# Optimization experiments

Hardware: AMD Instinct MI355X
Metric: run time of the kernel (lower is better)

Reference implementation:

```python
"""Hybrid interleaved diffusion / flow-matching backbone over latent tokens with a context prefix.

Inputs: x (BATCH, SEQ, D_MODEL) noisy latent tokens on a grid of width GRID_W (row = t // GRID_W,
column = t % GRID_W); c (BATCH, D_MODEL) per-sample conditioning; ctx (BATCH, CTX_LEN, D_MODEL)
context tokens; c_ctx (D_MODEL,) learned context modulation vector; per-layer weights.
Output: latent stream (BATCH, SEQ, D_MODEL).
Layer i uses token mixer i % 3 (0: windowed GQA with sinks, 1: Fourier mixing, 2: chunked gMLP
spatial gating) and is always followed by a SwiGLU FFN. Every sub-layer: pre-RMSNorm, adaLN
shift/scale/gate from SiLU(c) (latent) or SiLU(c_ctx) (context) through the same per-layer map.
Context tokens pass through the same weights and read only context tokens.
"""
import jax, jax.numpy as jnp
from jax import lax

D_MODEL = 2048
BATCH = 2
SEQ = 8192
DEPTH = 4

CTX_LEN = 256
GRID_W = 64
N_MIXERS = 3
EPS = 1e-6
N_HEADS = 16
N_KV_HEADS = 4
HEAD_DIM = D_MODEL // N_HEADS
KV_GROUP = N_HEADS // N_KV_HEADS
HQ = N_HEADS * HEAD_DIM
HKV = N_KV_HEADS * HEAD_DIM
WINDOW = 128
BLOCK = 128
ROPE_BASE = 10000.0
N_FOURIER_GROUPS = 8
FOURIER_GROUP_DIM = D_MODEL // N_FOURIER_GROUPS
SGU_CHUNK = 128
SGU_HALF = 3 * D_MODEL
N_SGU_GROUPS = 8
SGU_GROUP_DIM = SGU_HALF // N_SGU_GROUPS
D_FF = -(-8 * D_MODEL // (3 * 256)) * 256
N_ATTN_LAYERS = (DEPTH + N_MIXERS - 1) // N_MIXERS
N_FOURIER_LAYERS = (DEPTH + N_MIXERS - 2) // N_MIXERS
N_SGU_LAYERS = (DEPTH + N_MIXERS - 3) // N_MIXERS


def rms_norm(x, g):
    xf = x.astype(jnp.float32)
    y = xf * lax.rsqrt(jnp.mean(xf * xf, axis=-1, keepdims=True) + EPS)
    return (y * g.astype(jnp.float32)).astype(x.dtype)


def ada_params(cond, w, b):
    m = jax.nn.silu(cond) @ w + b
    return m.reshape(cond.shape[0], 6, 1, D_MODEL)


def modulated_norm(t, g, shift, scale):
    return rms_norm(t, g) * (1 + scale) + shift


def swiglu(h, w_gate, w_up, w_down):
    return (jax.nn.silu(h @ w_gate) * (h @ w_up)) @ w_down


def axial_rope_tables(n_rows, dtype):
    row, col = jnp.meshgrid(jnp.arange(n_rows), jnp.arange(GRID_W), indexing='ij')
    n_freq = HEAD_DIM // 4
    inv_freq = ROPE_BASE ** (-jnp.arange(n_freq, dtype=jnp.float32) / n_freq)
    ang = jnp.concatenate([row.reshape(-1, 1).astype(jnp.float32) * inv_freq,
                           col.reshape(-1, 1).astype(jnp.float32) * inv_freq], axis=-1)
    ang = jnp.concatenate([ang, ang], axis=-1)
    return jnp.cos(ang).astype(dtype), jnp.sin(ang).astype(dtype)


def apply_rope(t, cos, sin):
    t1, t2 = jnp.split(t, 2, axis=-1)
    rot = jnp.concatenate([-t2, t1], axis=-1)
    return t * cos[None, :, None, :] + rot * sin[None, :, None, :]


def windowed_gqa_mixer(hx, hc, w_qkv, w_o, q_g, k_g, sink, cos, sin, need_ctx):
    B, n, _ = hx.shape
    L = hc.shape[1]
    nb = n // BLOCK
    scale = HEAD_DIM ** -0.5
    neg = jnp.finfo(jnp.float32).min
    qkv = hx @ w_qkv
    q = rms_norm(qkv[..., :HQ].reshape(B, n, N_HEADS, HEAD_DIM), q_g)
    k = rms_norm(qkv[..., HQ:HQ + HKV].reshape(B, n, N_KV_HEADS, HEAD_DIM), k_g)
    v = qkv[..., HQ + HKV:].reshape(B, n, N_KV_HEADS, HEAD_DIM)
    q = apply_rope(q, cos, sin)
    k = apply_rope(k, cos, sin)
    kv_c = hc @ w_qkv[:, HQ:]
    kc = rms_norm(kv_c[..., :HKV].reshape(B, L, N_KV_HEADS, HEAD_DIM), k_g)
    vc = kv_c[..., HKV:].reshape(B, L, N_KV_HEADS, HEAD_DIM)
    sink_f = sink.astype(jnp.float32).reshape(N_KV_HEADS, KV_GROUP)

    qb = q.reshape(B, nb, BLOCK, N_KV_HEADS, KV_GROUP, HEAD_DIM)

    def band(t):
        tp = jnp.pad(t, ((0, 0), (BLOCK, BLOCK), (0, 0), (0, 0)))
        tp = tp.reshape(B, nb + 2, BLOCK, N_KV_HEADS, HEAD_DIM)
        return jnp.concatenate([tp[:, :-2], tp[:, 1:-1], tp[:, 2:]], axis=2)

    kw, vw = band(k), band(v)
    s_loc = jnp.einsum('bnqhgd,bnkhd->bhgnqk', qb, kw).astype(jnp.float32) * scale
    s_ctx = jnp.einsum('bnqhgd,bchd->bhgnqc', qb, kc).astype(jnp.float32) * scale
    blk = jnp.arange(nb)[:, None, None] * BLOCK
    qpos = blk + jnp.arange(BLOCK)[None, :, None]
    kpos = blk - BLOCK + jnp.arange(3 * BLOCK)[None, None, :]
    valid = (jnp.abs(kpos - qpos) <= WINDOW) & (kpos >= 0) & (kpos < n)
    s_loc = jnp.where(valid, s_loc, neg)
    sink_col = jnp.broadcast_to(sink_f[None, :, :, None, None, None], s_ctx.shape[:-1] + (1,))
    p = jax.nn.softmax(jnp.concatenate([sink_col, s_ctx, s_loc], axis=-1), axis=-1).astype(v.dtype)
    ox = (jnp.einsum('bhgnqc,bchd->bnqhgd', p[..., 1:1 + L], vc)
          + jnp.einsum('bhgnqk,bnkhd->bnqhgd', p[..., 1 + L:], vw))
    ox = ox.reshape(B, n, HQ) @ w_o
    if not need_ctx:
        return ox, None
    qc = rms_norm((hc @ w_qkv[:, :HQ]).reshape(B, L, N_KV_HEADS, KV_GROUP, HEAD_DIM), q_g)
    s_c = jnp.einsum('blhgd,bmhd->bhglm', qc, kc).astype(jnp.float32) * scale
    sink_c = jnp.broadcast_to(sink_f[None, :, :, None, None], s_c.shape[:-1] + (1,))
    pc = jax.nn.softmax(jnp.concatenate([sink_c, s_c], axis=-1), axis=-1).astype(vc.dtype)
    oc = jnp.einsum('bhglm,bmhd->blhgd', pc[..., 1:], vc).reshape(B, L, HQ) @ w_o
    return ox, oc


def fourier_mixer(h, w_f):
    B, n, _ = h.shape
    hg = h.astype(jnp.float32).reshape(B, n, N_FOURIER_GROUPS, FOURIER_GROUP_DIM)
    y = jnp.fft.fft2(hg, axes=(1, 3), norm='ortho').real.astype(h.dtype)
    return y.reshape(B, n, D_MODEL) @ w_f


def sgu_mixer(h, w_in, g_v, w_s, b_s, w_out):
    B, n, _ = h.shape
    z = jax.nn.gelu(h @ w_in, approximate=False)
    u, v = jnp.split(z, 2, axis=-1)
    v = rms_norm(v, g_v)
    vc = v.reshape(B, n // SGU_CHUNK, SGU_CHUNK, N_SGU_GROUPS, SGU_GROUP_DIM)
    s = jnp.einsum('gpq,bcqgd->bcpgd', w_s, vc) + b_s.T[:, :, None]
    return (u * s.reshape(B, n, SGU_HALF)) @ w_out


def setup_inputs(seed: int = 0) -> dict:
    key = jax.random.key(seed)
    ks = jax.random.split(key, 21)
    D = D_MODEL

    def nrm(k, shape, s):
        return jax.random.normal(k, shape, jnp.float32) * s

    return {
        'x': nrm(ks[0], (BATCH, SEQ, D), 1.0),
        'c': nrm(ks[1], (BATCH, D), 1.0),
        'ctx': nrm(ks[2], (BATCH, CTX_LEN, D), 1.0),
        'c_ctx': nrm(ks[3], (D,), 1.0),
        'w_ada': nrm(ks[4], (DEPTH, D, 6 * D), 0.5 * D ** -0.5),
        'b_ada': nrm(ks[5], (DEPTH, 6 * D), 0.01),
        'norm_g': 1.0 + nrm(ks[6], (DEPTH, 2, D), 0.02),
        'w_ffn_gate': nrm(ks[7], (DEPTH, D, D_FF), D ** -0.5),
        'w_ffn_up': nrm(ks[8], (DEPTH, D, D_FF), D ** -0.5),
        'w_ffn_down': nrm(ks[9], (DEPTH, D_FF, D), D_FF ** -0.5),
        'w_attn_qkv': nrm(ks[10], (N_ATTN_LAYERS, D, HQ + 2 * HKV), D ** -0.5),
        'w_attn_o': nrm(ks[11], (N_ATTN_LAYERS, HQ, D), HQ ** -0.5),
        'attn_q_g': 1.0 + nrm(ks[12], (N_ATTN_LAYERS, HEAD_DIM), 0.02),
        'attn_k_g': 1.0 + nrm(ks[13], (N_ATTN_LAYERS, HEAD_DIM), 0.02),
        'attn_sink': nrm(ks[14], (N_ATTN_LAYERS, N_HEADS), 0.5),
        'w_fourier': nrm(ks[15], (N_FOURIER_LAYERS, D, D), D ** -0.5),
        'w_sgu_in': nrm(ks[16], (N_SGU_LAYERS, D, 2 * SGU_HALF), D ** -0.5),
        'sgu_v_g': 1.0 + nrm(ks[17], (N_SGU_LAYERS, SGU_HALF), 0.02),
        'w_sgu_spatial': nrm(ks[18], (N_SGU_LAYERS, N_SGU_GROUPS, SGU_CHUNK, SGU_CHUNK), SGU_CHUNK ** -0.5),
        'b_sgu_spatial': 1.0 + nrm(ks[19], (N_SGU_LAYERS, N_SGU_GROUPS, SGU_CHUNK), 0.02),
        'w_sgu_out': nrm(ks[20], (N_SGU_LAYERS, SGU_HALF, D), SGU_HALF ** -0.5),
    }


def reference(x, c, ctx, c_ctx, w_ada, b_ada, norm_g, w_ffn_gate, w_ffn_up, w_ffn_down,
              w_attn_qkv, w_attn_o, attn_q_g, attn_k_g, attn_sink, w_fourier,
              w_sgu_in, sgu_v_g, w_sgu_spatial, b_sgu_spatial, w_sgu_out):
    n = x.shape[1]
    n_rows = n // GRID_W
    cos, sin = axial_rope_tables(n_rows, x.dtype)
    for i in range(DEPTH):
        kind = i % N_MIXERS
        j = i // N_MIXERS
        need_ctx = i < DEPTH - 1
        ctx_in = need_ctx or kind == 0
        mx = ada_params(c, w_ada[i], b_ada[i])
        hx = modulated_norm(x, norm_g[i, 0], mx[:, 0], mx[:, 1])
        if ctx_in:
            mc = ada_params(c_ctx[None], w_ada[i], b_ada[i])
            hc = modulated_norm(ctx, norm_g[i, 0], mc[:, 0], mc[:, 1])
        if kind == 0:
            ox, oc = windowed_gqa_mixer(hx, hc, w_attn_qkv[j], w_attn_o[j], attn_q_g[j],
                                        attn_k_g[j], attn_sink[j], cos, sin, need_ctx)
        elif kind == 1:
            ox = fourier_mixer(hx, w_fourier[j])
            oc = fourier_mixer(hc, w_fourier[j]) if need_ctx else None
        else:
            ox = sgu_mixer(hx, w_sgu_in[j], sgu_v_g[j], w_sgu_spatial[j], b_sgu_spatial[j], w_sgu_out[j])
            oc = (sgu_mixer(hc, w_sgu_in[j], sgu_v_g[j], w_sgu_spatial[j], b_sgu_spatial[j], w_sgu_out[j])
                  if need_ctx else None)
        x = x + mx[:, 2] * ox
        hx2 = modulated_norm(x, norm_g[i, 1], mx[:, 3], mx[:, 4])
        x = x + mx[:, 5] * swiglu(hx2, w_ffn_gate[i], w_ffn_up[i], w_ffn_down[i])
        if need_ctx:
            ctx = ctx + mc[:, 2] * oc
            hc2 = modulated_norm(ctx, norm_g[i, 1], mc[:, 3], mc[:, 4])
            ctx = ctx + mc[:, 5] * swiglu(hc2, w_ffn_gate[i], w_ffn_up[i], w_ffn_down[i])
    return x
```

## Files before the change

### kernel.hip

```cpp
#include <hip/hip_runtime.h>
#include <cstdio>
#include <cstdint>

#ifndef MK_PER_PHASE
#define MK_PER_PHASE 0
#endif

constexpr int D = 2048, NBATCH = 2, SEQ = 8192, CTXL = 256, DEPTH = 4;
constexpr int ML = NBATCH * SEQ, MC = NBATCH * CTXL, MT = ML + MC;
constexpr int NH = 16, NKV = 4, HD = 128, HQ = 2048, HKV = 512, NQKV = HQ + 2 * HKV;
constexpr int DFF = 5632, SGH = 6144, SGG = 768, NADA = 6 * D;
constexpr float EPS = 1e-6f;

constexpr size_t MiB = 1u << 20;
constexpr size_t WS_CTL = 0, CTL_ZERO_BYTES = 2 * MiB;
constexpr size_t WS_MX = 2 * MiB;
constexpr size_t WS_ROPE = 3 * MiB;
constexpr size_t WS_DC2 = 7 * MiB;
constexpr size_t WS_FC = WS_DC2 + 512 * 1024;
constexpr size_t WS_WGU = 8 * MiB;
constexpr size_t WS_WDN = WS_WGU + 4 * 44 * MiB;
constexpr size_t WS_WQKV = WS_WDN + 4 * 22 * MiB;
constexpr size_t WS_WO = WS_WQKV + 2 * 12 * MiB;
constexpr size_t WS_WF = WS_WO + 2 * 8 * MiB;
constexpr size_t WS_WSI = WS_WF + 8 * MiB;
constexpr size_t WS_WSO = WS_WSI + 48 * MiB;
constexpr size_t WS_XR = WS_WSO + 24 * MiB;
constexpr size_t WS_H = WS_XR + 132 * MiB;
constexpr size_t WS_AR = WS_H + 66 * MiB;
constexpr size_t AR_QKV = 0, AR_AO = 99 * MiB;
constexpr size_t AR_G = 0;
constexpr size_t AR_Z = 0;
constexpr size_t AR_XT = 0, AR_XTC = 128 * MiB, AR_F = 182 * MiB, AR_Y = 438 * MiB;
constexpr size_t WS_END = WS_AR + 504 * MiB;
constexpr int CW_TMO = 0;
constexpr int CW_BAR = 4096;
constexpr int CW_SSQ = 16384;
static_assert((CW_SSQ + MT) * 4 <= (int)CTL_ZERO_BYTES, "ctl");

#define GAS __attribute__((address_space(1)))
#define LAS __attribute__((address_space(3)))
typedef unsigned short bf16;
typedef unsigned short bf16_t;
typedef short bf16x8 __attribute__((ext_vector_type(8)));
typedef short s16x4 __attribute__((ext_vector_type(4)));
typedef float f32x4 __attribute__((ext_vector_type(4)));
typedef float f32x2 __attribute__((ext_vector_type(2)));
typedef float f32x16 __attribute__((ext_vector_type(16)));
typedef unsigned u32x4 __attribute__((ext_vector_type(4)));
typedef unsigned u32x2 __attribute__((ext_vector_type(2)));

__device__ __forceinline__ unsigned cvt_pk_bf16(float lo, float hi) { unsigned r; asm volatile("v_cvt_pk_bf16_f32 %0, %1, %2" : "=v"(r) : "v"(lo), "v"(hi)); return r; }
__device__ __forceinline__ float bf2f(unsigned short b) { return __uint_as_float(((unsigned)b) << 16); }

namespace pg8 {
#define PG8_LAS __attribute__((address_space(3)))
constexpr int BM = 256, BK = 64, HALF = 128, HTB = HALF * BK * 2, STAGE_BYTES = 8 * HTB, NXCD = 8, WGM = 8;
__host__ __device__ __forceinline__ int lds_byte(int r, int c) { const int st = (r >> 4) * 2 + (c >> 5), rr = r & 15, cc = c & 31, ob = rr * 64 + cc * 2; return st * 1024 + (ob ^ (((ob >> 9) & 1) << 5)); }
__host__ __device__ __forceinline__ void stage_rc(int b, int& R, int& C) { const int st = b / 1024, sb = b % 1024, swz = sb ^ (((sb >> 9) & 1) << 5); R = (st >> 1) * 16 + swz / 64; C = (st & 1) * 32 + (swz % 64) / 2; }
__host__ __device__ __forceinline__ int perm32(int rho) { const int n = rho >> 4, i = rho & 15; return 8 * (i >> 2) + 4 * n + (i & 3); }

struct Unit { const char* a; const char* b; long o; int pm, pn; };
struct Gemm { int lda, ldb, K; };

__device__ __forceinline__ void tile_of(int L, int nM, int nN, int& pm, int& pn) {
    const int nwg = nM * nN; int wgid = L;
    { const int q = nwg / NXCD, r = nwg % NXCD, xcd = wgid % NXCD, off = wgid / NXCD; wgid = (xcd < r ? xcd * (q + 1) : r * (q + 1) + (xcd - r) * q) + off; }
    const int nig = WGM * nN, gid = wgid / nig, fm = gid * WGM, gsz = (nM - fm) < WGM ? (nM - fm) : WGM;
    pm = fm + ((wgid % nig) % gsz); pn = (wgid % nig) / gsz;
}

__device__ __forceinline__ f32x2 gelu_pk(f32x2 v) {
    const f32x2 av = __builtin_elementwise_abs(v), d = av * 0.2316418882f + 1.0f;
    f32x2 t; t.x = __builtin_amdgcn_rcpf(d.x); t.y = __builtin_amdgcn_rcpf(d.y);
    f32x2 q = t * 0.5307027145f + (-0.7265760135f); q = q * t + 0.7107068705f; q = q * t + (-0.142248368f); q = q * t + 0.127414796f; q = q * t;
    const f32x2 s = (v * v) * (-0.72134752044f);
    f32x2 e; e.x = __builtin_amdgcn_exp2f(s.x); e.y = __builtin_amdgcn_exp2f(s.y);
    const f32x2 m = v * (q * e), r = v - m;
    f32x2 o; o.x = v.x < 0.f ? m.x : r.x; o.y = v.y < 0.f ? m.y : r.y; return o;
}

template <class Epi, class Sched, bool ALIGN_EPI = true, bool SP2 = true>
__device__ __forceinline__ void gemm_phase(PG8_LAS unsigned char* lds, const Gemm g, const Sched& S, const Epi& E) {
    int tid = threadIdx.x; asm volatile("" : "+v"(tid));
    const int wid = __builtin_amdgcn_readfirstlane(tid >> 6), lane = tid & 63, wr = wid >> 2, wc = wid & 3, fr = lane & 15, fq = lane >> 4;
    const int K = g.K, nt = K / BK;
    unsigned voffA[2], voffB[2];
#pragma unroll
    for (int i = 0; i < 2; ++i) { int R, C; stage_rc(tid * 16 + i * 8192, R, C); const int Rb = Epi::PERM ? ((R & ~31) + perm32(R & 31)) : R;
        voffA[i] = (unsigned)(R * g.lda + C) * 2u; voffB[i] = (unsigned)(Rb * g.ldb + C) * 2u; }
    const size_t kstep = (size_t)(BK * 2);
    const size_t hstepA = (size_t)HALF * g.lda * 2, hstepB = (size_t)HALF * g.ldb * 2;
    const unsigned ldsw = (unsigned)wid * 1024u;
    const int aoff = lds_byte(wr * 64 + fr, fq * 8), boff = lds_byte(wc * 32 + fr, fq * 8);
#define PG8_SA(b, h) (((b) * 2 + (h)) * HTB)
#define PG8_SB(b, h) ((4 + (b) * 2 + (h)) * HTB)
#define PG8_STAGE(bufoff, gbase, voff) do { _Pragma("unroll") for (int _i = 0; _i < 2; ++_i) \
        __builtin_amdgcn_global_load_lds((const unsigned*)((const char*)(gbase) + (voff)[_i]), (PG8_LAS unsigned*)(lds + (bufoff) + ldsw + _i * 8192), 16, 0, 0); } while (0)
#define PG8_LDA(dst, b, h) do { _Pragma("unroll") for (int m = 0; m < 4; ++m) _Pragma("unroll") for (int k = 0; k < 2; ++k) dst[m][k] = *(const PG8_LAS bf16x8*)(lds + PG8_SA(b, h) + aoff + m * 2048 + k * 1024); } while (0)
#define PG8_LDB(dst, b, h) do { _Pragma("unroll") for (int n = 0; n < 2; ++n) _Pragma("unroll") for (int k = 0; k < 2; ++k) dst[n][k] = *(const PG8_LAS bf16x8*)(lds + PG8_SB(b, h) + boff + n * 2048 + k * 1024); } while (0)
#define PG8_MMA(ai, bj, At, Bt) do { __builtin_amdgcn_s_setprio(1); _Pragma("unroll") for (int m = 0; m < 4; ++m) _Pragma("unroll") for (int n = 0; n < 2; ++n) _Pragma("unroll") for (int k = 0; k < 2; ++k) \
        acc[ai][bj][m][n] = __builtin_amdgcn_mfma_f32_16x16x32_bf16(Bt[n][k], At[m][k], acc[ai][bj][m][n], 0, 0, 0); __builtin_amdgcn_s_setprio(0); } while (0)
#define PG8_WAIT_V(n) asm volatile("s_waitcnt vmcnt(" #n ")" ::: "memory")
#define PG8_WAIT_L(n) asm volatile("s_waitcnt lgkmcnt(" #n ")" ::: "memory")
#define PG8_BAR __builtin_amdgcn_s_barrier()
#define PG8_SCHED __builtin_amdgcn_sched_barrier(0)
    Unit cur, nxt; int ui = 0;
    if (!S.next(0, cur)) return;
    f32x4 acc[2][2][4][2];
#pragma unroll
    for (int a = 0; a < 2; ++a)
#pragma unroll
        for (int b = 0; b < 2; ++b)
#pragma unroll
            for (int m = 0; m < 4; ++m)
#pragma unroll
                for (int n = 0; n < 2; ++n) acc[a][b][m][n] = (f32x4){0.f, 0.f, 0.f, 0.f};
    bf16x8 At[4][2], B0[2][2], B1[2][2];
    const char* cA = cur.a; const char* cB = cur.b;
    if constexpr (SP2) {
        PG8_STAGE(PG8_SB(0, 0), cB, voffB); PG8_STAGE(PG8_SB(0, 1), cB + hstepB, voffB); PG8_STAGE(PG8_SA(0, 0), cA, voffA); PG8_STAGE(PG8_SA(0, 1), cA + hstepA, voffA);
        if (wr == 1) PG8_BAR;
        PG8_WAIT_V(2); PG8_BAR;
        PG8_STAGE(PG8_SB(1, 0), cB + kstep, voffB); PG8_STAGE(PG8_SA(1, 0), cA + kstep, voffA); PG8_STAGE(PG8_SB(1, 1), cB + hstepB + kstep, voffB);
        PG8_WAIT_V(6); PG8_BAR;
    } else {
        PG8_STAGE(PG8_SB(0, 0), cB, voffB); PG8_STAGE(PG8_SA(0, 0), cA, voffA); PG8_STAGE(PG8_SB(0, 1), cB + hstepB, voffB); PG8_STAGE(PG8_SA(0, 1), cA + hstepA, voffA);
        if (wr == 1) PG8_BAR;
        PG8_WAIT_V(4); PG8_BAR;
        PG8_STAGE(PG8_SB(1, 0), cB + kstep, voffB); PG8_STAGE(PG8_SA(1, 0), cA + kstep, voffA); PG8_STAGE(PG8_SB(1, 1), cB + hstepB + kstep, voffB);
        PG8_WAIT_V(6); PG8_BAR;
    }
    for (;;) {
        const bool has_next = S.next(ui + 1, nxt);
        const char* nA = has_next ? nxt.a : cA; const char* nB = has_next ? nxt.b : cB;
        for (int t = 0; t < nt; t += 2) {
            const bool last = (t == nt - 2);
            const char* a1 = cA + (size_t)(t + 1) * kstep;
            const char* a2 = last ? nA : cA + (size_t)(t + 2) * kstep; const char* b2 = last ? nB : cB + (size_t)(t + 2) * kstep;
            const char* a3 = a2 + kstep; const char* b3 = b2 + kstep;
            if constexpr (SP2) {
            PG8_LDB(B0, 0, 0); PG8_LDB(B1, 0, 1); PG8_SCHED; PG8_LDA(At, 0, 0); PG8_STAGE(PG8_SA(1, 1), a1 + hstepA, voffA);
            PG8_WAIT_V(8); PG8_WAIT_L(0); PG8_BAR; PG8_MMA(0, 0, At, B0); PG8_MMA(0, 1, At, B1); PG8_BAR; PG8_SCHED;
            PG8_LDA(At, 0, 1); PG8_STAGE(PG8_SB(0, 0), b2, voffB); PG8_STAGE(PG8_SB(0, 1), b2 + hstepB, voffB); PG8_STAGE(PG8_SA(0, 0), a2, voffA);
            PG8_WAIT_V(8); PG8_WAIT_L(0); PG8_BAR; PG8_MMA(1, 0, At, B0); PG8_MMA(1, 1, At, B1); PG8_BAR; PG8_SCHED;
            PG8_LDB(B0, 1, 0); PG8_LDB(B1, 1, 1); PG8_SCHED; PG8_LDA(At, 1, 0); PG8_STAGE(PG8_SA(0, 1), a2 + hstepA, voffA);
            PG8_WAIT_V(8); PG8_WAIT_L(0); PG8_BAR; PG8_MMA(0, 0, At, B0); PG8_MMA(0, 1, At, B1); PG8_BAR; PG8_SCHED;
            PG8_LDA(At, 1, 1); PG8_STAGE(PG8_SB(1, 0), b3, voffB); PG8_STAGE(PG8_SB(1, 1), b3 + hstepB, voffB); PG8_STAGE(PG8_SA(1, 0), a3, voffA);
            PG8_WAIT_V(8); PG8_WAIT_L(0); PG8_BAR; PG8_MMA(1, 0, At, B0); PG8_MMA(1, 1, At, B1); PG8_BAR; PG8_SCHED;
            } else {
            PG8_LDB(B0, 0, 0); PG8_SCHED; PG8_LDA(At, 0, 0); PG8_STAGE(PG8_SA(1, 1), a1 + hstepA, voffA);
            PG8_WAIT_L(8); PG8_BAR; PG8_WAIT_L(0); PG8_MMA(0, 0, At, B0); PG8_BAR; PG8_SCHED;
            PG8_LDB(B1, 0, 1); PG8_STAGE(PG8_SB(0, 0), b2, voffB);
            PG8_BAR; PG8_WAIT_L(0); PG8_MMA(0, 1, At, B1); PG8_BAR;
            PG8_LDA(At, 0, 1); PG8_STAGE(PG8_SA(0, 0), a2, voffA);
            PG8_BAR; PG8_WAIT_L(0); PG8_MMA(1, 0, At, B0); PG8_BAR; PG8_SCHED;
            PG8_STAGE(PG8_SB(0, 1), b2 + hstepB, voffB);
            PG8_WAIT_V(6); PG8_BAR; PG8_MMA(1, 1, At, B1); PG8_BAR;
            PG8_LDB(B0, 1, 0); PG8_SCHED; PG8_LDA(At, 1, 0); PG8_STAGE(PG8_SA(0, 1), a2 + hstepA, voffA);
            PG8_WAIT_L(8); PG8_BAR; PG8_WAIT_L(0); PG8_MMA(0, 0, At, B0); PG8_BAR; PG8_SCHED;
            PG8_LDB(B1, 1, 1); PG8_STAGE(PG8_SB(1, 0), b3, voffB);
            PG8_BAR; PG8_WAIT_L(0); PG8_MMA(0, 1, At, B1); PG8_BAR;
            PG8_LDA(At, 1, 1); PG8_STAGE(PG8_SA(1, 0), a3, voffA);
            PG8_BAR; PG8_WAIT_L(0); PG8_MMA(1, 0, At, B0); PG8_BAR; PG8_SCHED;
            PG8_STAGE(PG8_SB(1, 1), b3 + hstepB, voffB);
            PG8_WAIT_V(6); PG8_BAR; PG8_MMA(1, 1, At, B1); PG8_BAR;
            }
        }
        if constexpr (ALIGN_EPI) { if (wr == 0) PG8_BAR; }
        E(acc, cur, wr, wc, fr, fq);
        if (!has_next) break;
#pragma unroll
        for (int a = 0; a < 2; ++a)
#pragma unroll
            for (int b = 0; b < 2; ++b)
#pragma unroll
                for (int m = 0; m < 4; ++m)
#pragma unroll
                    for (int n = 0; n < 2; ++n) acc[a][b][m][n] = (f32x4){0.f, 0.f, 0.f, 0.f};
        cur = nxt; cA = nA; cB = nB; ++ui;
        if constexpr (ALIGN_EPI) { if (wr == 1) PG8_BAR; }
    }
    PG8_WAIT_V(0);
    if constexpr (!ALIGN_EPI) { if (wr == 0) PG8_BAR; }
    PG8_BAR;
#undef PG8_SA
#undef PG8_SB
#undef PG8_STAGE
#undef PG8_LDA
#undef PG8_LDB
#undef PG8_MMA
#undef PG8_WAIT_V
#undef PG8_WAIT_L
#undef PG8_BAR
#undef PG8_SCHED
}
}
namespace pg8 {
__device__ __forceinline__ int bsel_of(int pm) { return pm < 32 ? 0 : (pm < 64 ? 1 : 2); }

template <int ACT, bool SSQ> struct EpiBf16 {
    static constexpr bool PERM = true;
    bf16_t* O; int ldc; float* ssq; int ssq_pn0;
    __device__ __forceinline__ void operator()(const f32x4 (&acc)[2][2][4][2], const Unit& u, int wr, int wc, int fr, int fq) const {
        bf16_t* base = O + u.o + (size_t)(wr * 64 + fr) * ldc + wc * 32 + 8 * fq;
        const bool do_ssq = SSQ && (u.pn >= ssq_pn0);
#pragma unroll
        for (int ai = 0; ai < 2; ++ai)
#pragma unroll
            for (int m = 0; m < 4; ++m) { bf16_t* rowp = base + (size_t)(ai * HALF + m * 16) * ldc; float s = 0.f;
#pragma unroll
                for (int bj = 0; bj < 2; ++bj) { f32x4 v0 = acc[ai][bj][m][0], v1 = acc[ai][bj][m][1];
                    if (ACT == 1) { f32x2 a = gelu_pk((f32x2){v0[0], v0[1]}), b = gelu_pk((f32x2){v0[2], v0[3]}), c = gelu_pk((f32x2){v1[0], v1[1]}), d = gelu_pk((f32x2){v1[2], v1[3]});
                        v0 = (f32x4){a.x, a.y, b.x, b.y}; v1 = (f32x4){c.x, c.y, d.x, d.y}; }
                    if (SSQ) s += (v0[0] * v0[0] + v0[1] * v0[1]) + (v0[2] * v0[2] + v0[3] * v0[3]) + (v1[0] * v1[0] + v1[1] * v1[1]) + (v1[2] * v1[2] + v1[3] * v1[3]);
                    u32x4 w; w.x = cvt_pk_bf16(v0[0], v0[1]); w.y = cvt_pk_bf16(v0[2], v0[3]); w.z = cvt_pk_bf16(v1[0], v1[1]); w.w = cvt_pk_bf16(v1[2], v1[3]);
                    *(u32x4*)(rowp + bj * HALF) = w; }
                if (SSQ) { if (do_ssq) { s += __shfl_xor(s, 16); s += __shfl_xor(s, 32);
                    if (fq == 0) atomicAdd(ssq + u.pm * BM + ai * HALF + wr * 64 + m * 16 + fr, s); } }
            }
    }
};

struct EpiRes {
    static constexpr bool PERM = false;
    const float* rin; float* rout; const float* gmx; const float* gb;
    __device__ __forceinline__ void operator()(const f32x4 (&acc)[2][2][4][2], const Unit& u, int wr, int wc, int fr, int fq) const {
        const int bs = bsel_of(u.pm); const int col0 = u.pn * BM + wc * 32 + 4 * fq;
        f32x4 gv[2][2];
#pragma unroll
        for (int bj = 0; bj < 2; ++bj)
#pragma unroll
            for (int n = 0; n < 2; ++n) gv[bj][n] = *(const f32x4*)(gmx + bs * NADA + col0 + bj * HALF + n * 16) + *(const f32x4*)(gb + col0 + bj * HALF + n * 16);
#pragma unroll
        for (int ai = 0; ai < 2; ++ai)
#pragma unroll
            for (int m = 0; m < 4; ++m) { const size_t off = (size_t)(u.pm * BM + ai * HALF + wr * 64 + m * 16 + fr) * D + col0;
#pragma unroll
                for (int bj = 0; bj < 2; ++bj)
#pragma unroll
                    for (int n = 0; n < 2; ++n) { const f32x4 x = *(const f32x4*)(rin + off + bj * HALF + n * 16); *(f32x4*)(rout + off + bj * HALF + n * 16) = x + gv[bj][n] * acc[ai][bj][m][n]; }
                if (m & 1) asm volatile("" ::: "memory"); }
    }
};

struct EpiSwiGLU {
    static constexpr bool PERM = true;
    bf16_t* G; int ldg;
    __device__ __forceinline__ void operator()(const f32x4 (&acc)[2][2][4][2], const Unit& u, int wr, int wc, int fr, int fq) const {
        bf16_t* base = G + u.o + (size_t)(wr * 64 + fr) * ldg + wc * 16 + 4 * fq;
#pragma unroll
        for (int ai = 0; ai < 2; ++ai)
#pragma unroll
            for (int m = 0; m < 4; ++m) { bf16_t* rowp = base + (size_t)(ai * HALF + m * 16) * ldg;
#pragma unroll
                for (int bj = 0; bj < 2; ++bj) { const f32x4 g = acc[ai][bj][m][0], up = acc[ai][bj][m][1]; f32x4 o;
#pragma unroll
                    for (int e = 0; e < 4; ++e) { const float sg = __builtin_amdgcn_rcpf(1.f + __builtin_amdgcn_exp2f(-1.4426950408889634f * g[e])); o[e] = g[e] * sg * up[e]; }
                    u32x2 w; w.x = cvt_pk_bf16(o[0], o[1]); w.y = cvt_pk_bf16(o[2], o[3]);
                    *(u32x2*)(rowp + bj * 64) = w; } }
    }
};

struct SchedRC {
    const char* A; const char* B; size_t atile, btile; long ldo; int ow, nM, nN, G, c;
    __device__ __forceinline__ bool next(int i, Unit& u) const {
        const long L = (long)i * G + c; if (L >= (long)nM * nN) return false;
        int pm, pn; tile_of((int)L, nM, nN, pm, pn);
        u.a = A + (size_t)pm * atile; u.b = B + (size_t)pn * btile; u.o = (long)pm * BM * ldo + (long)pn * ow; u.pm = pm; u.pn = pn; return true;
    }
};
__device__ __forceinline__ SchedRC make_rc(const bf16_t* A, int lda, const bf16_t* B, int ldb, int nM, int nN, long ldo, int ow, int G, int c) {
    SchedRC s; s.A = (const char*)A; s.B = (const char*)B; s.atile = (size_t)BM * lda * 2; s.btile = (size_t)BM * ldb * 2; s.ldo = ldo; s.ow = ow; s.nM = nM; s.nN = nN; s.G = G; s.c = c; return s;
}
}
typedef GAS unsigned gu32;
#define RLX_AGENT __ATOMIC_RELAXED, __HIP_MEMORY_SCOPE_AGENT
#define XB_TMO      128
#define XB_XCNT(j)  (256  + 64 * (j))
#define XB_XSUB(j)  (1280 + 64 * (j))
#define XB_XGEN(j)  (2304 + 64 * (j))
#define XB_TOP      3328
#define XB_TOPGEN   3392
#define XCD_BAR_WORDS 3456
#define XB_SPIN_CAP (1u << 18)
__device__ __forceinline__ unsigned xb_ld(unsigned* p)              { return __hip_atomic_load(p, __ATOMIC_RELAXED, __HIP_MEMORY_SCOPE_AGENT); }
__device__ __forceinline__ unsigned xb_add(unsigned* p, unsigned v) { return __hip_atomic_fetch_add(p, v, __ATOMIC_RELAXED, __HIP_MEMORY_SCOPE_AGENT); }
__device__ __forceinline__ unsigned xb_xcc_id() { return (unsigned)__builtin_amdgcn_s_getreg((3 << 11) | 20) & 0xFu; }
#define XB_SPIN(cond, bar) do { unsigned _sp = 0; while (cond) { __builtin_amdgcn_s_sleep(1); \
    if ((++_sp & 255u) == 0u) { if (xb_ld(&(bar)[XB_TMO])) break; if (_sp > XB_SPIN_CAP) { atomicAdd(&(bar)[XB_TMO], 1u); break; } } } } while (0)
struct XcdBarrier { unsigned* bar; unsigned x; volatile LAS unsigned* st; };
__device__ __forceinline__ XcdBarrier xcd_barrier_post(unsigned* bar, volatile LAS unsigned* st) {
    XcdBarrier b; b.bar = bar; b.x = xb_xcc_id(); b.st = st;
    if (threadIdx.x == 0) (void)xb_add(&bar[XB_XCNT(b.x)], 1u);
    return b;
}
__device__ __forceinline__ void xcd_barrier_complete(unsigned* bar, unsigned x, unsigned& nloc, unsigned& nx) {
    const unsigned G = gridDim.x * gridDim.y * gridDim.z;
    unsigned sum, cnt, mine, sp = 0u;
    for (;;) {
        sum = 0u; cnt = 0u; mine = 0u;
#pragma unroll
        for (unsigned j = 0; j < 16; ++j) { const unsigned c = xb_ld(&bar[XB_XCNT(j)]); sum += c; cnt += (c > 0u) ? 1u : 0u; mine = (j == x) ? c : mine; }
        if (sum == G) break;
        __builtin_amdgcn_s_sleep(1);
        if ((++sp & 255u) == 0u) { if (xb_ld(&bar[XB_TMO])) break; if (sp > XB_SPIN_CAP) { atomicAdd(&bar[XB_TMO], 1u); break; } }
    }
    nloc = mine > 0u ? mine : 1u; nx = cnt > 0u ? cnt : 1u;
}
__device__ __forceinline__ void xcd_barrier(const XcdBarrier& b) {
    asm volatile("s_waitcnt vmcnt(0)" ::: "memory");
    __syncthreads();
    if (threadIdx.x == 0) {
        unsigned* bar = b.bar;
        __builtin_amdgcn_s_waitcnt(0);
        unsigned nloc = b.st[0], nx = b.st[1];
        if (nloc == 0u) { xcd_barrier_complete(bar, b.x, nloc, nx); b.st[0] = nloc; b.st[1] = nx; }
        const unsigned old = xb_add(&bar[XB_XSUB(b.x)], 1u);
        const unsigned gen = old / nloc;
        if (old + 1u == (gen + 1u) * nloc) {
            __builtin_amdgcn_fence(__ATOMIC_RELEASE, "agent");
            asm volatile("s_waitcnt vmcnt(0)" ::: "memory");
            const unsigned og = xb_add(&bar[XB_TOP], 1u);
            const unsigned tg = og / nx;
            if (og + 1u == (tg + 1u) * nx) xb_add(&bar[XB_TOPGEN], 1u);
            else XB_SPIN(xb_ld(&bar[XB_TOPGEN]) == tg, bar);
            __builtin_amdgcn_fence(__ATOMIC_ACQUIRE, "agent");
            xb_add(&bar[XB_XGEN(b.x)], 1u);
            asm volatile("s_waitcnt vmcnt(0)" ::: "memory");
        } else {
            XB_SPIN(xb_ld(&bar[XB_XGEN(b.x)]) == gen, bar);
            __builtin_amdgcn_fence(__ATOMIC_ACQUIRE, "agent");
            asm volatile("s_waitcnt vmcnt(0)" ::: "memory");
        }
    }
    __syncthreads();
}
#define LDS_WAIT() asm volatile("s_waitcnt lgkmcnt(0)" ::: "memory")
#define VM_WAIT() asm volatile("s_waitcnt vmcnt(0)" ::: "memory")
__device__ __forceinline__ float wave_sum(float v) {
#pragma unroll
    for (int o = 1; o < 64; o <<= 1) v += __shfl_xor(v, o);
    return v;
}
__device__ __forceinline__ float silu_f(float x) { return x / (1.f + __expf(-x)); }

__device__ __forceinline__ void modnorm_phase(const float* xlat, const float* xctx, float* xr_out, bf16* H, const float* g, const float* mxl, const float* bl,
                                              int which, int nrows, int gw, int NGW, int lane) {
    asm volatile("" : "+v"(lane));
    int cur_bs = -1; f32x4 gs[8], sh[8];
    const int csh = (which * 3) * D, csc = (which * 3 + 1) * D;
    for (int row = gw; row < nrows; row += NGW) {
        const int bs = row < SEQ ? 0 : (row < ML ? 1 : 2);
        if (bs != cur_bs) {
#pragma unroll
            for (int j = 0; j < 8; ++j) { const int col = 4 * lane + 256 * j;
                const f32x4 gg = *(const f32x4*)(g + col);
                const f32x4 sc = *(const f32x4*)(mxl + bs * NADA + csc + col) + *(const f32x4*)(bl + csc + col);
                sh[j] = *(const f32x4*)(mxl + bs * NADA + csh + col) + *(const f32x4*)(bl + csh + col);
                gs[j] = gg * (sc + 1.0f); }
            cur_bs = bs;
        }
        const float* src = row < ML ? xlat + (size_t)row * D : xctx + (size_t)(row - ML) * D;
        f32x4 v[8]; float s = 0.f;
#pragma unroll
        for (int j = 0; j < 8; ++j) { v[j] = *(const f32x4*)(src + 4 * lane + 256 * j); s += (v[j].x * v[j].x + v[j].y * v[j].y) + (v[j].z * v[j].z + v[j].w * v[j].w); }
        const float r = 1.0f / sqrtf(wave_sum(s) * (1.0f / D) + EPS);
        bf16* hrow = H + (size_t)row * D;
#pragma unroll
        for (int j = 0; j < 8; ++j) { const f32x4 o = v[j] * r * gs[j] + sh[j]; u32x2 w; w.x = cvt_pk_bf16(o.x, o.y); w.y = cvt_pk_bf16(o.z, o.w);
            *(u32x2*)(hrow + 4 * lane + 256 * j) = w; }
        if (xr_out) {
#pragma unroll
            for (int j = 0; j < 8; ++j) *(f32x4*)(xr_out + (size_t)row * D + 4 * lane + 256 * j) = v[j];
        }
    }
}

__device__ __forceinline__ void qknorm_rope_phase(bf16* QKV, const float* qg, const float* kg, const f32x2* rope, int nrows, int gw, int NGW, int lane) {
    asm volatile("" : "+v"(lane));
    const int hl = lane >> 4, dl = (lane & 15) * 8;
    for (int row = gw; row < nrows; row += NGW) {
        bf16* rp = QKV + (size_t)row * NQKV;
        const bool lat = row < ML; const int t = row & (SEQ - 1);
#pragma unroll
        for (int it = 0; it < 5; ++it) {
            const int head = it * 4 + hl; bf16* p = rp + head * HD + dl;
            const u32x4 raw = *(const u32x4*)p; float v[8];
#pragma unroll
            for (int e = 0; e < 4; ++e) { v[2 * e] = __uint_as_float(raw[e] << 16); v[2 * e + 1] = __uint_as_float(raw[e] & 0xffff0000u); }
            float s = 0.f;
#pragma unroll
            for (int e = 0; e < 8; ++e) s += v[e] * v[e];
            s += __shfl_xor(s, 1); s += __shfl_xor(s, 2); s += __shfl_xor(s, 4); s += __shfl_xor(s, 8);
            const float r = 1.0f / sqrtf(s * (1.0f / HD) + EPS);
            const float* gp = (it < 4 ? qg : kg) + dl;
            const f32x4 g0 = *(const f32x4*)gp, g1 = *(const f32x4*)(gp + 4);
#pragma unroll
            for (int e = 0; e < 4; ++e) { v[e] *= r * g0[e]; v[4 + e] *= r * g1[e]; }
            float o[8];
            if (lat) {
                const f32x2* cs = rope + (size_t)t * 64 + (dl & 63);
#pragma unroll
                for (int e = 0; e < 8; ++e) { const float pr = __shfl_xor(v[e], 8); const f32x2 c = cs[e]; o[e] = v[e] * c.x + ((lane & 8) ? pr : -pr) * c.y; }
            } else {
#pragma unroll
                for (int e = 0; e < 8; ++e) o[e] = v[e];
            }
            u32x4 w; w.x = cvt_pk_bf16(o[0], o[1]); w.y = cvt_pk_bf16(o[2], o[3]); w.z = cvt_pk_bf16(o[4], o[5]); w.w = cvt_pk_bf16(o[6], o[7]);
            *(u32x4*)p = w;
        }
    }
}

__device__ __forceinline__ int dst_row_map(int n, int mode) { return mode == 0 ? n : ((n >> 2) * 8 + (n & 3) + (mode == 2 ? 4 : 0)); }
__device__ __forceinline__ void transpose_item(const float* W, int K, int N, bf16* WT, int mode, LAS float* scr, int item, int lane) {
    const int nblk = N / 32, kb = item / nblk, nb = item % nblk, k0 = 64 * kb, n0 = 32 * nb;
    const int lr = lane >> 3, lc = (lane & 7) * 4;
    f32x4 t[8];
#pragma unroll
    for (int i = 0; i < 8; ++i) t[i] = *(const f32x4*)(W + (size_t)(k0 + 8 * i + lr) * N + n0 + lc);
#pragma unroll
    for (int i = 0; i < 8; ++i) { LAS float* s = scr + (8 * i + lr) * 33 + lc; s[0] = t[i].x; s[1] = t[i].y; s[2] = t[i].z; s[3] = t[i].w; }
    LDS_WAIT(); asm volatile("" ::: "memory");
    const int c = lane & 7;
#pragma unroll
    for (int j = 0; j < 4; ++j) { const int n = (lane >> 3) + 8 * j; const LAS float* s = scr + (8 * c) * 33 + n;
        u32x4 o; o.x = cvt_pk_bf16(s[0 * 33], s[1 * 33]); o.y = cvt_pk_bf16(s[2 * 33], s[3 * 33]); o.z = cvt_pk_bf16(s[4 * 33], s[5 * 33]); o.w = cvt_pk_bf16(s[6 * 33], s[7 * 33]);
        *(u32x4*)(WT + (size_t)dst_row_map(n0 + n, mode) * K + k0 + 8 * c) = o; }
    LDS_WAIT(); asm volatile("" ::: "memory");
}
struct TrJob { const float* W; bf16* WT; int K, N, mode, nitems; };
struct KArgs { const float* in[21]; float* out; unsigned char* ws; int ph_lo, ph_hi; };
enum { I_X = 0, I_C, I_CTX, I_CCTX, I_WADA, I_BADA, I_NORMG, I_WG, I_WU, I_WD, I_WQKV, I_WO, I_QG, I_KG, I_SINK, I_WF, I_WSI, I_SVG, I_WSS, I_BSS, I_WSOUT };
constexpr int CW_QUEUE = 64;
constexpr int TR_FFN = 5632, TR_TOTAL = 98304, IT_F = 16384, IT_DC = 256, IT_FC = 256, IT_ROPE = 1024, IT_TOTAL = TR_TOTAL + IT_F + IT_DC + IT_FC + IT_ROPE;
constexpr float F_SCALE_LAT = 0.00069053396600248786f;
constexpr float F_SCALE_CTX = 0.00390625f;

__device__ __forceinline__ void prologue_item(const KArgs& a, int r, LAS float* scr, int lane) {
    unsigned char* ws = a.ws;
    if (r < TR_TOTAL) {
        if (r < 12 * TR_FFN) { const int kind = r / (4 * TR_FFN), l = (r / TR_FFN) & 3, it = r % TR_FFN;
            if (kind == 0)      transpose_item(a.in[I_WG] + (size_t)l * D * DFF, D, DFF, (bf16*)(ws + WS_WGU + (size_t)l * 44 * MiB), 1, scr, it, lane);
            else if (kind == 1) transpose_item(a.in[I_WU] + (size_t)l * D * DFF, D, DFF, (bf16*)(ws + WS_WGU + (size_t)l * 44 * MiB), 2, scr, it, lane);
            else                transpose_item(a.in[I_WD] + (size_t)l * DFF * D, DFF, D, (bf16*)(ws + WS_WDN + (size_t)l * 22 * MiB), 0, scr, it, lane);
            return; }
        r -= 12 * TR_FFN;
        if (r < 6144) { const int j = r / 3072; transpose_item(a.in[I_WQKV] + (size_t)j * D * NQKV, D, NQKV, (bf16*)(ws + WS_WQKV + (size_t)j * 12 * MiB), 0, scr, r % 3072, lane); return; }
        r -= 6144;
        if (r < 4096) { const int j = r / 2048; transpose_item(a.in[I_WO] + (size_t)j * HQ * D, HQ, D, (bf16*)(ws + WS_WO + (size_t)j * 8 * MiB), 0, scr, r % 2048, lane); return; }
        r -= 4096;
        if (r < 2048) { transpose_item(a.in[I_WF], D, D, (bf16*)(ws + WS_WF), 0, scr, r, lane); return; }
        r -= 2048;
        if (r < 12288) { transpose_item(a.in[I_WSI], D, 2 * SGH, (bf16*)(ws + WS_WSI), 0, scr, r, lane); return; }
        r -= 12288;
        transpose_item(a.in[I_WSOUT], SGH, D, (bf16*)(ws + WS_WSO), 0, scr, r, lane); return;
    }
    r -= TR_TOTAL;
    if (r < IT_F) {
        const int k = r >> 1, reim = r & 1; bf16* dst = (bf16*)(ws + WS_AR + AR_F) + (size_t)k * 16384 + reim * 8192;
        for (int it = 0; it < 16; ++it) { const int t0 = it * 512 + lane * 8; float v[8];
#pragma unroll
            for (int e = 0; e < 8; ++e) { const int idx = ((k * (t0 + e)) + reim * 2048) & 8191; v[e] = F_SCALE_LAT * __builtin_amdgcn_cosf((float)idx * (1.0f / 8192.0f)); }
            u32x4 w; w.x = cvt_pk_bf16(v[0], v[1]); w.y = cvt_pk_bf16(v[2], v[3]); w.z = cvt_pk_bf16(v[4], v[5]); w.w = cvt_pk_bf16(v[6], v[7]);
            *(u32x4*)(dst + t0) = w; }
        return; }
    r -= IT_F;
    if (r < IT_DC) {
        const int e0 = r * 512 + lane * 8, row = e0 >> 8, c0 = e0 & 255, m = row & 255, reim = row >> 8; float v[8];
#pragma unroll
        for (int e = 0; e < 8; ++e) { const float fr = (float)((m * (c0 + e)) & 255) * (1.0f / 256.0f); v[e] = reim ? __builtin_amdgcn_sinf(fr) : __builtin_amdgcn_cosf(fr); }
        u32x4 w; w.x = cvt_pk_bf16(v[0], v[1]); w.y = cvt_pk_bf16(v[2], v[3]); w.z = cvt_pk_bf16(v[4], v[5]); w.w = cvt_pk_bf16(v[6], v[7]);
        *(u32x4*)((bf16*)(ws + WS_DC2) + e0) = w; return; }
    r -= IT_DC;
    if (r < IT_FC) {
        const int e0 = r * 512 + lane * 8, k = e0 >> 9, c0 = e0 & 511, reim = c0 >> 8, l0 = c0 & 255; float v[8];
#pragma unroll
        for (int e = 0; e < 8; ++e) { const int idx = ((k * (l0 + e)) + reim * 64) & 255; v[e] = F_SCALE_CTX * __builtin_amdgcn_cosf((float)idx * (1.0f / 256.0f)); }
        u32x4 w; w.x = cvt_pk_bf16(v[0], v[1]); w.y = cvt_pk_bf16(v[2], v[3]); w.z = cvt_pk_bf16(v[4], v[5]); w.w = cvt_pk_bf16(v[6], v[7]);
        *(u32x4*)((bf16*)(ws + WS_FC) + e0) = w; return; }
    r -= IT_FC;
    {
        f32x2* dst = (f32x2*)(ws + WS_ROPE) + (size_t)r * 512 + lane * 8;
#pragma unroll
        for (int e = 0; e < 8; ++e) { const int idx = r * 512 + lane * 8 + e, t = idx >> 6, f = idx & 63;
            const float inv = __builtin_amdgcn_exp2f(-(float)(f & 31) * (13.287712379549449f / 32.0f));
            const float ang = (float)(f < 32 ? (t >> 6) : (t & 63)) * inv, rev = ang * 0.15915494309189535f;
            dst[e] = (f32x2){__builtin_amdgcn_cosf(rev), __builtin_amdgcn_sinf(rev)}; }
    }
}

__device__ __forceinline__ void prologue_phase(const KArgs& a, LAS unsigned char* lds, gu32* ctl, int tid, int lane, int wave) {
    asm volatile("" : "+v"(tid), "+v"(lane));
    if (blockIdx.x < 192) {
        const int l = blockIdx.x / 48, jb = blockIdx.x % 48;
        LAS float* sl = (LAS float*)lds;
        LAS float* part = (LAS float*)(lds + 24576);
        for (int i = tid; i < 3 * D; i += 512) { const int r = i / D, k = i % D; const float cv = r < 2 ? a.in[I_C][r * D + k] : a.in[I_CCTX][k]; sl[i] = silu_f(cv); }
        __syncthreads();
        const float* wp = a.in[I_WADA] + ((size_t)l * D + wave * 256) * NADA + jb * 256 + 4 * lane;
        f32x4 a0 = {0.f, 0.f, 0.f, 0.f}, a1 = a0, a2 = a0;
        for (int k = 0; k < 256; k += 8) { f32x4 w[8];
#pragma unroll
            for (int e = 0; e < 8; ++e) w[e] = *(const f32x4*)(wp + (size_t)(k + e) * NADA);
#pragma unroll
            for (int e = 0; e < 8; ++e) { const int kk = wave * 256 + k + e; a0 += w[e] * sl[kk]; a1 += w[e] * sl[D + kk]; a2 += w[e] * sl[2 * D + kk]; } }
        *(LAS f32x4*)(part + (wave * 3 + 0) * 256 + 4 * lane) = a0; *(LAS f32x4*)(part + (wave * 3 + 1) * 256 + 4 * lane) = a1; *(LAS f32x4*)(part + (wave * 3 + 2) * 256 + 4 * lane) = a2;
        __syncthreads();
        for (int i = tid; i < 768; i += 512) { const int r = i >> 8, j = i & 255; float s = 0.f;
#pragma unroll
            for (int w = 0; w < 8; ++w) s += part[(w * 3 + r) * 256 + j];
            ((float*)(a.ws + WS_MX))[((size_t)l * 3 + r) * NADA + jb * 256 + j] = s; }
        __syncthreads();
    }
    LAS float* scr = (LAS float*)(lds + wave * 16384);
    for (;;) {
        unsigned base = 0; if (lane == 0) base = __hip_atomic_fetch_add((unsigned*)(ctl + CW_QUEUE), 8u, RLX_AGENT);
        base = (unsigned)__builtin_amdgcn_readfirstlane((int)base);
        if (base >= (unsigned)IT_TOTAL) break;
        for (int i = 0; i < 8; ++i) { const int it = (int)base + i; if (it < IT_TOTAL) prologue_item(a, it, scr, lane); }
    }
}
namespace attn {
constexpr float SCALE = 0.08838834764831845f;
constexpr float THR = 8.f;
constexpr int SHM_K = 64 * 128 * 2, SHM_V = 64 * 128 * 2;
constexpr int OFF_V = 0, OFF_K = 2 * SHM_V, OFF_WS = 2 * SHM_V + 2 * SHM_K, LDS_BYTES = OFF_WS + 8 * 64 * 4;
#define KSWZ(row, colB) ((row) * 256 + ((colB) ^ (((row) & 7) << 4)))
#define SBAR() __builtin_amdgcn_sched_barrier(0)
__device__ __forceinline__ int v_st(int k, int c) { const int kk = (k & ~0xC) | ((k & 4) << 1) | ((k & 8) >> 1); return ((kk >> 3) * 4 + (c >> 5)) * 512 + ((kk & 7) * 32 + (c & 31)) * 2; }
__device__ __forceinline__ int v_rd_base(int lane) { return ((lane & 3) << 3) | (((lane >> 2) & 3) << 6) | (((lane >> 4) & 1) << 5) | (((lane >> 5) & 1) << 8); }
__device__ __forceinline__ int crow(int r, int hi) { return (r & 3) + 8 * (r >> 2) + 4 * hi; }
__device__ __forceinline__ void mask_tile(f32x16& p0, f32x16& p1, int dq, unsigned W) {
    const float NEG = -__builtin_inff();
#pragma unroll
    for (int r = 0; r < 16; ++r) { const int c = (r & 3) + 8 * (r >> 2);
        if ((unsigned)(dq - c) >= W) p0[r] = NEG;
        if ((unsigned)(dq - c - 32) >= W) p1[r] = NEG; }
}
__device__ __forceinline__ void partialSM(f32x16& p0, f32x16& p1, float& m_reg, float& mn, float& alpha) {
    float pmax = p0[0];
#pragma unroll
    for (int r = 1; r < 16; ++r) pmax = fmaxf(pmax, p0[r]);
#pragma unroll
    for (int r = 0; r < 16; ++r) pmax = fmaxf(pmax, p1[r]);
    { auto rr = __builtin_amdgcn_permlane32_swap(__float_as_uint(pmax), __float_as_uint(pmax), false, false);
      pmax = fmaxf(__uint_as_float(rr[0]), __uint_as_float(rr[1])); }
    constexpr float C2 = 1.4426950408889634f * SCALE;
    if (__builtin_expect(__all((pmax - m_reg) * SCALE <= THR), 1)) { mn = m_reg; alpha = 1.f; }
    else { mn = fmaxf(m_reg, pmax); alpha = __builtin_amdgcn_exp2f((m_reg - mn) * C2); m_reg = mn; }
    const float mnL = -mn * C2;
#pragma unroll
    for (int r = 0; r < 16; ++r) p0[r] = fmaf(p0[r], C2, mnL);
#pragma unroll
    for (int r = 0; r < 16; ++r) p1[r] = fmaf(p1[r], C2, mnL);
#pragma unroll
    for (int r = 0; r < 16; ++r) p0[r] = __builtin_amdgcn_exp2f(p0[r]);
}
__device__ __forceinline__ void finishSM(f32x16& p0, f32x16& p1, float alpha, float& l_reg, bf16x8& pa0, bf16x8& pa1, bf16x8& pa2, bf16x8& pa3) {
#pragma unroll
    for (int r = 0; r < 16; ++r) p1[r] = __builtin_amdgcn_exp2f(p1[r]);
    float ps = 0;
#pragma unroll
    for (int r = 0; r < 16; ++r) ps += p0[r];
#pragma unroll
    for (int r = 0; r < 16; ++r) ps += p1[r];
    { auto rr = __builtin_amdgcn_permlane32_swap(__float_as_uint(ps), __float_as_uint(ps), false, false);
      ps = __uint_as_float(rr[0]) + __uint_as_float(rr[1]); }
    l_reg = l_reg * alpha + ps;
#define PK4(P, B_, OUT) do { unsigned a0 = cvt_pk_bf16(P[B_+0], P[B_+1]), a1 = cvt_pk_bf16(P[B_+2], P[B_+3]);                          \
        unsigned b0 = cvt_pk_bf16(P[B_+4], P[B_+5]), b1 = cvt_pk_bf16(P[B_+6], P[B_+7]);                                             \
        auto r0 = __builtin_amdgcn_permlane32_swap(a0, b0, false, false); auto r1 = __builtin_amdgcn_permlane32_swap(a1, b1, false, false); \
        u32x4 w = {r0[0], r1[0], r0[1], r1[1]}; OUT = *reinterpret_cast<bf16x8*>(&w); } while (0)
    PK4(p0, 0, pa0); PK4(p0, 8, pa1); PK4(p1, 0, pa2); PK4(p1, 8, pa3);
#undef PK4
}
template <int KB>
__device__ __forceinline__ void qkt(f32x16& p0, f32x16& p1, const char* K_lds, int r32, int hi, const bf16x8* qr) {
    p0 = f32x16{}; p1 = f32x16{};
    const char* kb[4];
#pragma unroll
    for (int dd = 0; dd < 4; ++dd) kb[dd] = K_lds + KB * SHM_K + KSWZ(r32, (dd * 16 + hi * 8) * 2);
#pragma unroll
    for (int d0 = 0; d0 < 8; ++d0) { const char* a = kb[d0 & 3] + (d0 >> 2) * 128;
        bf16x8 b0 = *reinterpret_cast<const bf16x8*>(a);
        bf16x8 b1 = *reinterpret_cast<const bf16x8*>(a + 32 * 256);
        p0 = __builtin_amdgcn_mfma_f32_32x32x16_bf16(b0, qr[d0], p0, 0, 0, 0);
        p1 = __builtin_amdgcn_mfma_f32_32x32x16_bf16(b1, qr[d0], p1, 0, 0, 0); }
}
#define TRRD(dst, off) asm volatile("ds_read_b64_tr_b16 %0, %1 offset:%2" : "=&v"(dst) : "v"(vb0), "i"(off) : "memory")
#define PV_D0(oacc, vbuf, d0, pa0, pa1, pa2, pa3) do { s16x4 l0, l1, l2, l3, h0, h1, h2, h3; constexpr int b_ = (vbuf) + (d0) * 512; \
        TRRD(l0, b_); TRRD(h0, b_ + 2048); TRRD(l1, b_ + 4096); TRRD(h1, b_ + 6144); TRRD(l2, b_ + 8192); TRRD(h2, b_ + 10240); TRRD(l3, b_ + 12288); TRRD(h3, b_ + 14336); \
        asm volatile("s_waitcnt lgkmcnt(0)" ::: "memory"); SBAR(); \
        oacc = __builtin_amdgcn_mfma_f32_32x32x16_bf16(pa0, (bf16x8){l0[0], l0[1], l0[2], l0[3], h0[0], h0[1], h0[2], h0[3]}, oacc, 0, 0, 0);   \
        oacc = __builtin_amdgcn_mfma_f32_32x32x16_bf16(pa1, (bf16x8){l1[0], l1[1], l1[2], l1[3], h1[0], h1[1], h1[2], h1[3]}, oacc, 0, 0, 0);   \
        oacc = __builtin_amdgcn_mfma_f32_32x32x16_bf16(pa2, (bf16x8){l2[0], l2[1], l2[2], l2[3], h2[0], h2[1], h2[2], h2[3]}, oacc, 0, 0, 0);   \
        oacc = __builtin_amdgcn_mfma_f32_32x32x16_bf16(pa3, (bf16x8){l3[0], l3[1], l3[2], l3[3], h3[0], h3[1], h3[2], h3[3]}, oacc, 0, 0, 0); } while (0)
template <int VB>
__device__ __forceinline__ void pv_tile(f32x16* o, int vb0, bf16x8 pa0, bf16x8 pa1, bf16x8 pa2, bf16x8 pa3) {
    PV_D0(o[0], VB * SHM_V, 0, pa0, pa1, pa2, pa3); PV_D0(o[1], VB * SHM_V, 1, pa0, pa1, pa2, pa3);
    PV_D0(o[2], VB * SHM_V, 2, pa0, pa1, pa2, pa3); PV_D0(o[3], VB * SHM_V, 3, pa0, pa1, pa2, pa3);
}

struct AUnit { int qrow0, klat0, kctx0, kh, tb; };

__device__ __forceinline__ void attn_unit(const bf16* QKV, bf16* AO, const float* sink, const AUnit u, char* lds) {
    int tid = threadIdx.x; asm volatile("" : "+v"(tid));
    const int wid = __builtin_amdgcn_readfirstlane(tid >> 6), lane = tid & 63, r32 = lane & 31, hi = lane >> 5;
    const int hq = u.kh * 4 + (wid >> 1), half = wid & 1;
    char* V_lds = lds + OFF_V; char* K_lds = lds + OFF_K;
    float* wsc = (float*)(lds + OFF_WS) + wid * 64; float* li_l = wsc; float* al_l = wsc + 32;
    const int sr = tid >> 4, sc = (tid & 15) * 8, vst0 = v_st(sr, sc), vst1 = v_st(32 + sr, sc), kws = KSWZ(sr, sc * 2);
    const int vb0 = (int)(uintptr_t)V_lds + v_rd_base(lane);
    int jlo = 0, nwin = 0;
    if (u.tb >= 0) { jlo = u.tb - 2 < 0 ? 0 : u.tb - 2; const int jhi = u.tb + 2 > SEQ / 64 - 1 ? SEQ / 64 - 1 : u.tb + 2; nwin = jhi - jlo + 1; }
    const int NT = 4 + nwin;
    const bf16* kvbase = QKV + HQ + u.kh * HD + sc;
    bf16x8 st_k0, st_k1, st_v0, st_v1;
#define A_KROW(t) ((t) < 4 ? u.kctx0 + 64 * (t) : u.klat0 + 64 * (jlo + (t) - 4))
#define A_LOAD(t) do { const bf16* p_ = kvbase + (size_t)(A_KROW(t) + sr) * NQKV; st_k0 = *(const bf16x8*)p_; st_k1 = *(const bf16x8*)(p_ + (size_t)32 * NQKV); \
                       st_v0 = *(const bf16x8*)(p_ + HKV); st_v1 = *(const bf16x8*)(p_ + (size_t)32 * NQKV + HKV); } while (0)
#define A_WRITE(bf) do { *(bf16x8*)(K_lds + (bf) * SHM_K + kws) = st_k0; *(bf16x8*)(K_lds + (bf) * SHM_K + kws + 32 * 256) = st_k1; \
                         *(bf16x8*)(V_lds + (bf) * SHM_V + vst0) = st_v0; *(bf16x8*)(V_lds + (bf) * SHM_V + vst1) = st_v1; } while (0)
    A_LOAD(0);
    bf16x8 qr[8];
    { const bf16* qp = QKV + (size_t)(u.qrow0 + 32 * half + r32) * NQKV + hq * HD + hi * 8;
#pragma unroll
      for (int d0 = 0; d0 < 8; ++d0) qr[d0] = *(const bf16x8*)(qp + d0 * 16); }
    float m_reg = sink[hq] * (1.0f / SCALE), l_reg = 1.0f; f32x16 o[4] = {};
    const int qpos128 = 64 * u.tb + 32 * half + r32 + 128 - 4 * hi;
    VM_WAIT(); A_WRITE(0);
    __syncthreads();
#define A_RESC(a) do { if (__any((a) < 1.f)) { if (hi == 0) al_l[r32] = (a); asm volatile("s_waitcnt lgkmcnt(0)" ::: "memory");              \
                     _Pragma("unroll") for (int d_ = 0; d_ < 4; ++d_) _Pragma("unroll") for (int r = 0; r < 16; ++r) o[d_][r] *= al_l[crow(r, hi)]; } } while (0)
#define A_COMPUTE(BUF, t) do { f32x16 p0, p1; float mn, alpha; bf16x8 pa0, pa1, pa2, pa3; \
        qkt<BUF>(p0, p1, K_lds, r32, hi, qr); \
        if ((t) >= 4) { const int blk = jlo + (t) - 4; if (blk == u.tb - 2 || blk == u.tb + 2) mask_tile(p0, p1, qpos128 - 64 * blk, 257u); } \
        partialSM(p0, p1, m_reg, mn, alpha); A_RESC(alpha); finishSM(p0, p1, alpha, l_reg, pa0, pa1, pa2, pa3); SBAR(); \
        pv_tile<BUF>(o, vb0, pa0, pa1, pa2, pa3); } while (0)
    for (int t = 0; t < NT; t += 2) {
        if (t + 1 < NT) A_LOAD(t + 1);
        A_COMPUTE(0, t);
        if (t + 1 < NT) { VM_WAIT(); A_WRITE(1); }
        __syncthreads();
        if (t + 1 >= NT) break;
        if (t + 2 < NT) A_LOAD(t + 2);
        A_COMPUTE(1, t + 1);
        if (t + 2 < NT) { VM_WAIT(); A_WRITE(0); }
        __syncthreads();
    }
    if (hi == 0) li_l[r32] = l_reg; asm volatile("s_waitcnt lgkmcnt(0)" ::: "memory");
    bf16* Ow = AO + (size_t)(u.qrow0 + 32 * half) * D + hq * HD;
#pragma unroll
    for (int r = 0; r < 16; ++r) { const int orow = crow(r, hi); const float rl = __builtin_amdgcn_rcpf(li_l[orow]);
#pragma unroll
        for (int d0 = 0; d0 < 4; ++d0) { const float v = o[d0][r] * rl; const float vn = __shfl_xor(v, 1);
            if ((r32 & 1) == 0) *(unsigned*)(Ow + (size_t)orow * D + d0 * 32 + r32) = cvt_pk_bf16(v, vn); } }
    asm volatile("s_waitcnt lgkmcnt(0)" ::: "memory");
    __syncthreads();
#undef A_KROW
#undef A_LOAD
#undef A_WRITE
#undef A_RESC
#undef A_COMPUTE
}

__device__ __forceinline__ void attn_phase(const bf16* QKV, bf16* AO, const float* sink, bool with_ctx, int vcu, int G, char* lds) {
    for (int uid = vcu * 4; uid < 1024; uid += G * 4) {
        for (int i = 0; i < 4; ++i) { const int id = uid + i, bk = id >> 7, b = bk >> 2; AUnit u; u.kh = bk & 3; u.tb = id & 127;
            u.qrow0 = b * SEQ + 64 * u.tb; u.klat0 = b * SEQ; u.kctx0 = ML + b * CTXL; attn_unit(QKV, AO, sink, u, lds); }
    }
    if (with_ctx) for (int id = vcu; id < 32; id += G) { AUnit u; const int b = id >> 4; u.kh = (id >> 2) & 3; u.tb = -1; u.qrow0 = ML + b * CTXL + 64 * (id & 3); u.klat0 = 0; u.kctx0 = ML + b * CTXL;
        attn_unit(QKV, AO, sink, u, lds); }
}

__device__ __forceinline__ void sgu_unit(bf16* Z, const float* ssq, const float* wsp, const float* bsp, const float* gvv, int chunk, int g, char* lds) {
    int tid = threadIdx.x; asm volatile("" : "+v"(tid));
    const int wid = __builtin_amdgcn_readfirstlane(tid >> 6), lane = tid & 63, r32 = lane & 31, hi = lane >> 5;
    const int pb = wid & 3, dh = wid >> 2, R0 = chunk * 128;
    char* V_lds = lds;
    const int sr = tid >> 4, sc = (tid & 15) * 8, vst0 = v_st(sr, sc), vst1 = v_st(32 + sr, sc);
    const int vb0 = (int)(uintptr_t)V_lds + v_rd_base(lane);
    bf16x8 pa[8];
    { const float* wrow = wsp + ((size_t)(g * 128 + pb * 32 + r32)) * 128 + 8 * hi; const float* sq = ssq + R0 + 8 * hi;
#pragma unroll
      for (int ks = 0; ks < 8; ++ks) { const f32x4 w0 = *(const f32x4*)(wrow + ks * 16), w1 = *(const f32x4*)(wrow + ks * 16 + 4); const f32x4 s0 = *(const f32x4*)(sq + ks * 16), s1 = *(const f32x4*)(sq + ks * 16 + 4);
          float v[8];
#pragma unroll
          for (int e = 0; e < 4; ++e) { v[e] = w0[e] / sqrtf(s0[e] * (1.0f / SGH) + EPS); v[4 + e] = w1[e] / sqrtf(s1[e] * (1.0f / SGH) + EPS); }
          u32x4 w; w.x = cvt_pk_bf16(v[0], v[1]); w.y = cvt_pk_bf16(v[2], v[3]); w.z = cvt_pk_bf16(v[4], v[5]); w.w = cvt_pk_bf16(v[6], v[7]); pa[ks] = *reinterpret_cast<bf16x8*>(&w); } }
    float bias[16];
#pragma unroll
    for (int r = 0; r < 16; ++r) bias[r] = bsp[g * 128 + pb * 32 + crow(r, hi)];
    const bf16* vsrc = Z + (size_t)(R0 + sr) * (2 * SGH) + SGH + g * SGG + sc;
    bf16x8 s00, s01, s10, s11;
#define S_LOAD(db) do { const bf16* p_ = vsrc + (db) * 128; s00 = *(const bf16x8*)p_; s01 = *(const bf16x8*)(p_ + (size_t)32 * 2 * SGH); \
                        s10 = *(const bf16x8*)(p_ + (size_t)64 * 2 * SGH); s11 = *(const bf16x8*)(p_ + (size_t)96 * 2 * SGH); } while (0)
#define S_WRITE() do { *(bf16x8*)(V_lds + vst0) = s00; *(bf16x8*)(V_lds + vst1) = s01; *(bf16x8*)(V_lds + SHM_V + vst0) = s10; *(bf16x8*)(V_lds + SHM_V + vst1) = s11; } while (0)
    S_LOAD(0);
    for (int db = 0; db < 6; ++db) {
        VM_WAIT(); S_WRITE();
        __syncthreads();
        if (db + 1 < 6) S_LOAD(db + 1);
        f32x16 o0 = {}, o1 = {};
        if (dh == 0) { PV_D0(o0, 0, 0, pa[0], pa[1], pa[2], pa[3]); PV_D0(o0, SHM_V, 0, pa[4], pa[5], pa[6], pa[7]); PV_D0(o1, 0, 1, pa[0], pa[1], pa[2], pa[3]); PV_D0(o1, SHM_V, 1, pa[4], pa[5], pa[6], pa[7]); }
        else         { PV_D0(o0, 0, 2, pa[0], pa[1], pa[2], pa[3]); PV_D0(o0, SHM_V, 2, pa[4], pa[5], pa[6], pa[7]); PV_D0(o1, 0, 3, pa[0], pa[1], pa[2], pa[3]); PV_D0(o1, SHM_V, 3, pa[4], pa[5], pa[6], pa[7]); }
        const int colb = g * SGG + db * 128 + dh * 64 + r32; const float gv0 = gvv[colb], gv1 = gvv[colb + 32];
        bf16* up = Z + (size_t)(R0 + pb * 32) * (2 * SGH) + colb;
#pragma unroll
        for (int r = 0; r < 16; ++r) { const int p = crow(r, hi); const float t0 = gv0 * o0[r] + bias[r], t1 = gv1 * o1[r] + bias[r];
            const float t0n = __shfl_xor(t0, 1), t1n = __shfl_xor(t1, 1);
            if ((r32 & 1) == 0) { unsigned* q0 = (unsigned*)(up + (size_t)p * (2 * SGH)); unsigned* q1 = (unsigned*)(up + (size_t)p * (2 * SGH) + 32);
                const unsigned ua = *q0, ub = *q1;
                *q0 = cvt_pk_bf16(__uint_as_float(ua << 16) * t0, __uint_as_float(ua & 0xffff0000u) * t0n);
                *q1 = cvt_pk_bf16(__uint_as_float(ub << 16) * t1, __uint_as_float(ub & 0xffff0000u) * t1n); } }
        __syncthreads();
    }
#undef S_LOAD
#undef S_WRITE
}
#undef TRRD
}
constexpr int NWAVES = 8;
constexpr int RING_BYTES = 131072, LDSCTL_OFF = RING_BYTES, LDS_BYTES = 147456;
constexpr int NPH = 31;

struct Ctx { KArgs a; LAS unsigned char* lds; gu32* ctl; XcdBarrier bar; int tid, lane, wave, vcu, G, gw, NGW, lo, hi; };
#define PH_IN(k) (C.lo <= (k) && (k) < C.hi)
#define PH_SEAM(k) do { if (!MK_PER_PHASE && (k) + 1 < C.hi) xcd_barrier(C.bar); } while (0)
#define WSP(T, off) ((T*)(C.a.ws + (off)))

struct SchedF {
    const char* A; const char* B; int mode, G, c;
    __device__ __forceinline__ bool next(int i, pg8::Unit& u) const {
        const int L = i * G + c; u.pm = 0; u.pn = 0;
        if (mode == 0) { if (L >= 1024) return false; const int b = L >> 9, rem = L & 511, gr = rem >> 5, tt = rem & 31, g = gr >> 1, reim = gr & 1;
            u.a = A + (size_t)reim * 256 * 256 * 2; u.b = B + ((size_t)(b * SEQ + tt * 256) * D + g * 256) * 2; u.o = (long)(b * D + g * 256) * 16384 + reim * 8192 + tt * 256; return true; }
        if (mode == 1) { if (L >= 32) return false; const int b = L >> 4, gr = L & 15, g = gr >> 1, reim = gr & 1;
            u.a = A + (size_t)reim * 256 * 256 * 2; u.b = B + ((size_t)(ML + b * CTXL) * D + g * 256) * 2; u.o = (long)(b * D + g * 256) * 512 + reim * 256; return true; }
        if (mode == 2) { if (L >= 512) return false; const int b = L >> 8; int pm, pn; pg8::tile_of(L & 255, 32, 8, pm, pn);
            u.a = A + (size_t)pm * 256 * 16384 * 2; u.b = B + (size_t)(b * D + pn * 256) * 16384 * 2; u.o = (long)(b * SEQ + pm * 256) * D + pn * 256; return true; }
        if (L >= 16) return false; { const int b = L >> 3, pn = L & 7;
            u.a = A; u.b = B + (size_t)(b * D + pn * 256) * 512 * 2; u.o = (long)(ML + b * CTXL) * D + pn * 256; return true; }
    }
};

template <int PH0> __device__ __forceinline__ void ffn_block(Ctx& C, int l, int nM) {
    const float* mxl = WSP(const float, WS_MX) + (size_t)l * 3 * NADA; const float* bl = C.a.in[I_BADA] + (size_t)l * NADA;
    float* XR = WSP(float, WS_XR); bf16* H = WSP(bf16, WS_H); bf16* Gb = WSP(bf16, WS_AR + AR_G);
    if (PH_IN(PH0)) { modnorm_phase(XR, XR + (size_t)ML * D, nullptr, H, C.a.in[I_NORMG] + (size_t)(l * 2 + 1) * D, mxl, bl, 1, nM * 256, C.gw, C.NGW, C.lane); PH_SEAM(PH0); }
    if (PH_IN(PH0 + 1)) { const pg8::SchedRC S = pg8::make_rc(H, D, WSP(const bf16, WS_WGU + (size_t)l * 44 * MiB), D, nM, 44, DFF, 128, C.G, (int)blockIdx.x);
        const pg8::EpiSwiGLU E{Gb, DFF};
        pg8::gemm_phase<pg8::EpiSwiGLU, pg8::SchedRC>(C.lds, pg8::Gemm{D, D, D}, S, E); PH_SEAM(PH0 + 1); }
    if (PH_IN(PH0 + 2)) { const pg8::SchedRC S = pg8::make_rc(Gb, DFF, WSP(const bf16, WS_WDN + (size_t)l * 22 * MiB), DFF, nM, 8, D, 256, C.G, (int)blockIdx.x);
        const pg8::EpiRes E{XR, l == DEPTH - 1 ? C.a.out : XR, mxl + 5 * D, bl + 5 * D};
        pg8::gemm_phase<pg8::EpiRes, pg8::SchedRC>(C.lds, pg8::Gemm{DFF, DFF, DFF}, S, E); PH_SEAM(PH0 + 2); }
}

template <int PH0> __device__ __forceinline__ void attn_block(Ctx& C, int l, int j, bool first, bool ctx_out) {
    const float* mxl = WSP(const float, WS_MX) + (size_t)l * 3 * NADA; const float* bl = C.a.in[I_BADA] + (size_t)l * NADA;
    float* XR = WSP(float, WS_XR); bf16* H = WSP(bf16, WS_H); bf16* QKV = WSP(bf16, WS_AR + AR_QKV); bf16* AO = WSP(bf16, WS_AR + AR_AO);
    if (PH_IN(PH0)) { modnorm_phase(first ? C.a.in[I_X] : XR, first ? C.a.in[I_CTX] : XR + (size_t)ML * D, first ? XR : nullptr, H, C.a.in[I_NORMG] + (size_t)(l * 2) * D, mxl, bl, 0, MT, C.gw, C.NGW, C.lane); PH_SEAM(PH0); }
    if (PH_IN(PH0 + 1)) { const pg8::SchedRC S = pg8::make_rc(H, D, WSP(const bf16, WS_WQKV + (size_t)j * 12 * MiB), D, 66, 12, NQKV, 256, C.G, (int)blockIdx.x);
        const pg8::EpiBf16<0, false> E{QKV, NQKV, nullptr, 0};
        pg8::gemm_phase<pg8::EpiBf16<0, false>, pg8::SchedRC>(C.lds, pg8::Gemm{D, D, D}, S, E); PH_SEAM(PH0 + 1); }
    if (PH_IN(PH0 + 2)) { qknorm_rope_phase(QKV, C.a.in[I_QG] + j * HD, C.a.in[I_KG] + j * HD, WSP(const f32x2, WS_ROPE), MT, C.gw, C.NGW, C.lane); PH_SEAM(PH0 + 2); }
    if (PH_IN(PH0 + 3)) { attn::attn_phase(QKV, AO, C.a.in[I_SINK] + j * NH, ctx_out, C.vcu, C.G, (char*)C.lds); PH_SEAM(PH0 + 3); }
    if (PH_IN(PH0 + 4)) { const pg8::SchedRC S = pg8::make_rc(AO, D, WSP(const bf16, WS_WO + (size_t)j * 8 * MiB), D, ctx_out ? 66 : 64, 8, D, 256, C.G, (int)blockIdx.x);
        const pg8::EpiRes E{XR, XR, mxl + 2 * D, bl + 2 * D};
        pg8::gemm_phase<pg8::EpiRes, pg8::SchedRC>(C.lds, pg8::Gemm{D, D, D}, S, E); PH_SEAM(PH0 + 4); }
}

__global__ void __launch_bounds__(NWAVES * 64, 2) mega(KArgs args) {
    extern __shared__ __attribute__((aligned(16))) unsigned char lds_raw[];
    Ctx C; C.a = args; C.lds = (LAS unsigned char*)lds_raw; C.ctl = (gu32*)(args.ws + WS_CTL);
    C.tid = threadIdx.x; C.lane = C.tid & 63; C.wave = __builtin_amdgcn_readfirstlane(C.tid >> 6);
    C.G = gridDim.x; { const int bx = blockIdx.x; C.vcu = (C.G % 8 == 0) ? (bx % 8) * (C.G / 8) + bx / 8 : bx; }
    C.gw = C.vcu * NWAVES + C.wave; C.NGW = C.G * NWAVES; C.lo = args.ph_lo; C.hi = args.ph_hi;
    volatile LAS unsigned* MISC = (volatile LAS unsigned*)(C.lds + LDSCTL_OFF);
    for (int u = C.tid; u < (LDS_BYTES - LDSCTL_OFF) / 4; u += NWAVES * 64) ((LAS unsigned*)(C.lds + LDSCTL_OFF))[u] = 0u;
    __syncthreads();
    C.bar.bar = (unsigned*)(C.ctl + CW_BAR); C.bar.x = 0; C.bar.st = nullptr;
    if (!MK_PER_PHASE) C.bar = xcd_barrier_post((unsigned*)(C.ctl + CW_BAR), MISC + 8);

    float* XR = WSP(float, WS_XR); bf16* H = WSP(bf16, WS_H);
    if (PH_IN(0)) { prologue_phase(C.a, C.lds, C.ctl, C.tid, C.lane, C.wave); PH_SEAM(0); }
    attn_block<1>(C, 0, 0, true, true);
    ffn_block<6>(C, 0, 66);
    {
        const int l = 1; const float* mxl = WSP(const float, WS_MX) + (size_t)l * 3 * NADA; const float* bl = C.a.in[I_BADA] + (size_t)l * NADA;
        bf16* XT = WSP(bf16, WS_AR + AR_XT); bf16* XTC = WSP(bf16, WS_AR + AR_XTC); bf16* Fm = WSP(bf16, WS_AR + AR_F); bf16* Y = WSP(bf16, WS_AR + AR_Y);
        if (PH_IN(9)) { modnorm_phase(XR, XR + (size_t)ML * D, nullptr, H, C.a.in[I_NORMG] + (size_t)(l * 2) * D, mxl, bl, 0, MT, C.gw, C.NGW, C.lane); PH_SEAM(9); }
        if (PH_IN(10)) {
            { const SchedF S{(const char*)WSP(bf16, WS_DC2), (const char*)H, 0, C.G, (int)blockIdx.x}; const pg8::EpiBf16<0, false> E{XT, 16384, nullptr, 0};
              pg8::gemm_phase<pg8::EpiBf16<0, false>, SchedF>(C.lds, pg8::Gemm{256, D, 256}, S, E); }
            { const SchedF S{(const char*)WSP(bf16, WS_DC2), (const char*)H, 1, C.G, C.G - 1 - (int)blockIdx.x}; const pg8::EpiBf16<0, false> E{XTC, 512, nullptr, 0};
              pg8::gemm_phase<pg8::EpiBf16<0, false>, SchedF>(C.lds, pg8::Gemm{256, D, 256}, S, E); }
            PH_SEAM(10); }
        if (PH_IN(11)) {
            { const SchedF S{(const char*)Fm, (const char*)XT, 2, C.G, (int)blockIdx.x}; const pg8::EpiBf16<0, false> E{Y, D, nullptr, 0};
              pg8::gemm_phase<pg8::EpiBf16<0, false>, SchedF>(C.lds, pg8::Gemm{16384, 16384, 16384}, S, E); }
            { const SchedF S{(const char*)WSP(bf16, WS_FC), (const char*)XTC, 3, C.G, C.G - 1 - (int)blockIdx.x}; const pg8::EpiBf16<0, false> E{Y, D, nullptr, 0};
              pg8::gemm_phase<pg8::EpiBf16<0, false>, SchedF>(C.lds, pg8::Gemm{512, 512, 512}, S, E); }
            PH_SEAM(11); }
        if (PH_IN(12)) { const pg8::SchedRC S = pg8::make_rc(Y, D, WSP(const bf16, WS_WF), D, 66, 8, D, 256, C.G, (int)blockIdx.x);
            const pg8::EpiRes E{XR, XR, mxl + 2 * D, bl + 2 * D};
            pg8::gemm_phase<pg8::EpiRes, pg8::SchedRC>(C.lds, pg8::Gemm{D, D, D}, S, E); PH_SEAM(12); }
    }
    ffn_block<13>(C, 1, 66);
    {
        const int l = 2; const float* mxl = WSP(const float, WS_MX) + (size_t)l * 3 * NADA; const float* bl = C.a.in[I_BADA] + (size_t)l * NADA;
        bf16* Z = WSP(bf16, WS_AR + AR_Z); float* SSQ = (float*)(C.a.ws + WS_CTL) + CW_SSQ;
        if (PH_IN(16)) { modnorm_phase(XR, XR + (size_t)ML * D, nullptr, H, C.a.in[I_NORMG] + (size_t)(l * 2) * D, mxl, bl, 0, MT, C.gw, C.NGW, C.lane); PH_SEAM(16); }
        if (PH_IN(17)) { const pg8::SchedRC S = pg8::make_rc(H, D, WSP(const bf16, WS_WSI), D, 66, 48, 2 * SGH, 256, C.G, (int)blockIdx.x);
            const pg8::EpiBf16<1, true> E{Z, 2 * SGH, SSQ, 24};
            pg8::gemm_phase<pg8::EpiBf16<1, true>, pg8::SchedRC>(C.lds, pg8::Gemm{D, D, D}, S, E); PH_SEAM(17); }
        if (PH_IN(18)) { for (int uid = C.vcu; uid < (MT / 128) * 8; uid += C.G) attn::sgu_unit(Z, SSQ, C.a.in[I_WSS], C.a.in[I_BSS], C.a.in[I_SVG], uid >> 3, uid & 7, (char*)C.lds); PH_SEAM(18); }
        if (PH_IN(19)) { const pg8::SchedRC S = pg8::make_rc(Z, 2 * SGH, WSP(const bf16, WS_WSO), SGH, 66, 8, D, 256, C.G, (int)blockIdx.x);
            const pg8::EpiRes E{XR, XR, mxl + 2 * D, bl + 2 * D};
            pg8::gemm_phase<pg8::EpiRes, pg8::SchedRC>(C.lds, pg8::Gemm{2 * SGH, SGH, SGH}, S, E); PH_SEAM(19); }
    }
    ffn_block<20>(C, 2, 66);
    attn_block<23>(C, 3, 1, false, false);
    ffn_block<28>(C, 3, 64);
}

extern "C" void kernel_launch(void* const* d_in, const int* in_sizes, int n_in, void* d_out, int out_size, void* d_ws, size_t ws_size, hipStream_t stream) {
    static int grid = 0;
    if (grid == 0) {
        if (n_in != 21 || in_sizes[0] != ML * D || out_size != ML * D || ws_size < WS_END) { fprintf(stderr, "kernel_launch: unexpected shapes (n_in %d, in0 %d, out %d, ws %zu < %zu)\n", n_in, n_in > 0 ? in_sizes[0] : -1, out_size, ws_size, (size_t)WS_END); grid = -1; return; }
        int dev = 0, cus = 0, per_cu = 0;
        if (hipGetDevice(&dev) != hipSuccess || hipDeviceGetAttribute(&cus, hipDeviceAttributeMultiprocessorCount, dev) != hipSuccess) { grid = -1; return; }
        if (hipFuncSetAttribute((const void*)mega, hipFuncAttributeMaxDynamicSharedMemorySize, LDS_BYTES) != hipSuccess) { fprintf(stderr, "kernel_launch: hipFuncSetAttribute failed\n"); grid = -1; return; }
        if (hipOccupancyMaxActiveBlocksPerMultiprocessor(&per_cu, (const void*)mega, NWAVES * 64, LDS_BYTES) != hipSuccess || per_cu < 1) fprintf(stderr, "kernel_launch: occupancy query says %d\n", per_cu);
        (void)hipGetLastError();
        grid = cus;
    }
    if (grid < 0) return;
    if (hipMemsetAsync((char*)d_ws + WS_CTL, 0, CTL_ZERO_BYTES, stream) != hipSuccess) return;
    KArgs a{};
    for (int i = 0; i < 21; ++i) a.in[i] = (const float*)d_in[i];
    a.out = (float*)d_out; a.ws = (unsigned char*)d_ws;
#if MK_PER_PHASE
    for (int ph = 0; ph < NPH; ++ph) { a.ph_lo = ph; a.ph_hi = ph + 1; hipLaunchKernelGGL(mega, dim3(grid), dim3(NWAVES * 64), LDS_BYTES, stream, a); }
#else
    a.ph_lo = 0; a.ph_hi = NPH; hipLaunchKernelGGL(mega, dim3(grid), dim3(NWAVES * 64), LDS_BYTES, stream, a);
#endif
}
```

Baseline: 8.700 ms.

## Factor latent Fourier sequence DFT into 64x128 row-column stages with twiddles

Replaces the dense 8192-point DFT along the sequence, previously a 16384-wide GEMM against a precomputed DFT matrix, with a Cooley-Tukey style factorization. It runs a 64-point DFT GEMM, applies a twiddle-factor epilogue, then runs a 128-point DFT GEMM, which adds one more phase. Small DFT tables are generated in place of the large matrix, and the GEMM B-operand addressing gains strided split-row support. The aim is to cut GEMM FLOPs and workspace traffic for the Fourier mixer, at the cost of an extra phase, more intermediate writes and extra bf16 rounding steps.

New measurement: 7.925 ms. 1.1x faster.

```diff
diff --git a/kernel.hip b/kernel.hip
--- a/kernel.hip
+++ b/kernel.hip
@@ -17,7 +17,9 @@
 constexpr size_t WS_MX = 2 * MiB;
 constexpr size_t WS_ROPE = 3 * MiB;
 constexpr size_t WS_DC2 = 7 * MiB;
+constexpr size_t WS_DB = WS_DC2 + 256 * 1024;
 constexpr size_t WS_FC = WS_DC2 + 512 * 1024;
+constexpr size_t WS_DA = WS_DC2 + 768 * 1024;
 constexpr size_t WS_WGU = 8 * MiB;
 constexpr size_t WS_WDN = WS_WGU + 4 * 44 * MiB;
 constexpr size_t WS_WQKV = WS_WDN + 4 * 22 * MiB;
@@ -31,8 +33,8 @@
 constexpr size_t AR_QKV = 0, AR_AO = 99 * MiB;
 constexpr size_t AR_G = 0;
 constexpr size_t AR_Z = 0;
-constexpr size_t AR_XT = 0, AR_XTC = 128 * MiB, AR_F = 182 * MiB, AR_Y = 438 * MiB;
-constexpr size_t WS_END = WS_AR + 504 * MiB;
+constexpr size_t AR_XA = 0, AR_XB = 128 * MiB, AR_XTC = 256 * MiB, AR_Y = 260 * MiB;
+constexpr size_t WS_END = WS_AR + 396 * MiB;
 constexpr int CW_TMO = 0;
 constexpr int CW_BAR = 4096;
 constexpr int CW_SSQ = 16384;
@@ -61,7 +63,8 @@
 __host__ __device__ __forceinline__ int perm32(int rho) { const int n = rho >> 4, i = rho & 15; return 8 * (i >> 2) + 4 * n + (i & 3); }
 
 struct Unit { const char* a; const char* b; long o; int pm, pn; };
-struct Gemm { int lda, ldb, K; };
+struct Gemm { int lda, ldb, K, bs_log2, ldb_hi; long hsB; };
+__device__ __forceinline__ Gemm mk_gemm(int lda, int ldb, int K) { Gemm g; g.lda = lda; g.ldb = ldb; g.K = K; g.bs_log2 = 7; g.ldb_hi = 0; g.hsB = (long)HALF * ldb; return g; }
 
 __device__ __forceinline__ void tile_of(int L, int nM, int nN, int& pm, int& pn) {
     const int nwg = nM * nN; int wgid = L;
@@ -88,9 +91,9 @@
     unsigned voffA[2], voffB[2];
 #pragma unroll
     for (int i = 0; i < 2; ++i) { int R, C; stage_rc(tid * 16 + i * 8192, R, C); const int Rb = Epi::PERM ? ((R & ~31) + perm32(R & 31)) : R;
-        voffA[i] = (unsigned)(R * g.lda + C) * 2u; voffB[i] = (unsigned)(Rb * g.ldb + C) * 2u; }
+        voffA[i] = (unsigned)(R * g.lda + C) * 2u; voffB[i] = (unsigned)((Rb & ((1 << g.bs_log2) - 1)) * g.ldb + (Rb >> g.bs_log2) * g.ldb_hi + C) * 2u; }
     const size_t kstep = (size_t)(BK * 2);
-    const size_t hstepA = (size_t)HALF * g.lda * 2, hstepB = (size_t)HALF * g.ldb * 2;
+    const size_t hstepA = (size_t)HALF * g.lda * 2, hstepB = (size_t)g.hsB * 2;
     const unsigned ldsw = (unsigned)wid * 1024u;
     const int aoff = lds_byte(wr * 64 + fr, fq * 8), boff = lds_byte(wc * 32 + fr, fq * 8);
 #define PG8_SA(b, h) (((b) * 2 + (h)) * HTB)
@@ -262,6 +265,60 @@
     }
 };
 
+struct EpiF1 {
+    static constexpr bool PERM = true;
+    bf16_t* O;
+    __device__ __forceinline__ void operator()(const f32x4 (&acc)[2][2][4][2], const Unit& u, int wr, int wc, int fr, int fq) const {
+        bf16_t* base = O + u.o + (size_t)(wr * 64 + fr) * 256 + (size_t)(wc >> 1) * 262144 + 32 * (wc & 1) + 8 * fq;
+#pragma unroll
+        for (int ai = 0; ai < 2; ++ai)
+#pragma unroll
+            for (int m = 0; m < 4; ++m)
+#pragma unroll
+                for (int bj = 0; bj < 2; ++bj) { const f32x4 v0 = acc[ai][bj][m][0], v1 = acc[ai][bj][m][1];
+                    u32x4 w; w.x = cvt_pk_bf16(v0[0], v0[1]); w.y = cvt_pk_bf16(v0[2], v0[3]); w.z = cvt_pk_bf16(v1[0], v1[1]); w.w = cvt_pk_bf16(v1[2], v1[3]);
+                    *(u32x4*)(base + (size_t)(ai * HALF + m * 16) * 256 + (size_t)bj * 2 * 262144) = w; }
+    }
+};
+struct EpiFA {
+    static constexpr bool PERM = true;
+    bf16_t* O;
+    __device__ __forceinline__ void operator()(const f32x4 (&acc)[2][2][4][2], const Unit& u, int wr, int wc, int fr, int fq) const {
+        const int t20 = 32 * wc + 8 * fq;
+        bf16_t* base = O + u.o + (size_t)wr * 256 + t20;
+#pragma unroll
+        for (int m = 0; m < 4; ++m) { int k1 = 16 * m + fr; asm volatile("" : "+v"(k1));     u32x4 wre[2], wim[2];
+#pragma unroll
+            for (int e2 = 0; e2 < 4; ++e2) { float cs[2], sn[2];
+#pragma unroll
+                for (int q = 0; q < 2; ++q) { const float fr_ = (float)((k1 * (t20 + 2 * e2 + q)) & 8191) * (1.0f / 8192.0f); cs[q] = __builtin_amdgcn_cosf(fr_); sn[q] = __builtin_amdgcn_sinf(fr_); }
+#pragma unroll
+                for (int bj = 0; bj < 2; ++bj) { float zr[2], zi[2];
+#pragma unroll
+                    for (int q = 0; q < 2; ++q) { const int e = 2 * e2 + q; const float a = acc[0][bj][m][e >> 2][e & 3], b = acc[1][bj][m][e >> 2][e & 3];
+                        zr[q] = a * cs[q] + b * sn[q]; zi[q] = b * cs[q] - a * sn[q]; }
+                    wre[bj][e2] = cvt_pk_bf16(zr[0], zr[1]); wim[bj][e2] = cvt_pk_bf16(zi[0], zi[1]); }
+                __builtin_amdgcn_sched_barrier(0); }
+#pragma unroll
+            for (int bj = 0; bj < 2; ++bj) { bf16_t* p = base + (size_t)k1 * 524288 + (size_t)bj * 512; *(u32x4*)p = wre[bj]; *(u32x4*)(p + 128) = wim[bj]; } }
+    }
+};
+struct EpiFB {
+    static constexpr bool PERM = true;
+    bf16_t* O;
+    __device__ __forceinline__ void operator()(const f32x4 (&acc)[2][2][4][2], const Unit& u, int wr, int wc, int fr, int fq) const {
+        bf16_t* base = O + u.o + (size_t)(64 * wr + fr) * (64 * D) + wc * 32 + 8 * fq;
+#pragma unroll
+        for (int ai = 0; ai < 2; ++ai)
+#pragma unroll
+            for (int m = 0; m < 4; ++m)
+#pragma unroll
+                for (int bj = 0; bj < 2; ++bj) { const f32x4 v0 = acc[ai][bj][m][0], v1 = acc[ai][bj][m][1];
+                    u32x4 w; w.x = cvt_pk_bf16(v0[0], v0[1]); w.y = cvt_pk_bf16(v0[2], v0[3]); w.z = cvt_pk_bf16(v1[0], v1[1]); w.w = cvt_pk_bf16(v1[2], v1[3]);
+                    *(u32x4*)(base + (size_t)(16 * m) * (64 * D) + ai * 1024 + bj * HALF) = w; }
+    }
+};
+
 struct SchedRC {
     const char* A; const char* B; size_t atile, btile; long ldo; int ow, nM, nN, G, c;
     __device__ __forceinline__ bool next(int i, Unit& u) const {
@@ -434,7 +491,7 @@
 struct KArgs { const float* in[21]; float* out; unsigned char* ws; int ph_lo, ph_hi; };
 enum { I_X = 0, I_C, I_CTX, I_CCTX, I_WADA, I_BADA, I_NORMG, I_WG, I_WU, I_WD, I_WQKV, I_WO, I_QG, I_KG, I_SINK, I_WF, I_WSI, I_SVG, I_WSS, I_BSS, I_WSOUT };
 constexpr int CW_QUEUE = 64;
-constexpr int TR_FFN = 5632, TR_TOTAL = 98304, IT_F = 16384, IT_DC = 256, IT_FC = 256, IT_ROPE = 1024, IT_TOTAL = TR_TOTAL + IT_F + IT_DC + IT_FC + IT_ROPE;
+constexpr int TR_FFN = 5632, TR_TOTAL = 98304, IT_F = 384, IT_DC = 256, IT_FC = 256, IT_ROPE = 1024, IT_TOTAL = TR_TOTAL + IT_F + IT_DC + IT_FC + IT_ROPE;
 constexpr float F_SCALE_LAT = 0.00069053396600248786f;
 constexpr float F_SCALE_CTX = 0.00390625f;
 
@@ -459,12 +516,22 @@
     }
     r -= TR_TOTAL;
     if (r < IT_F) {
-        const int k = r >> 1, reim = r & 1; bf16* dst = (bf16*)(ws + WS_AR + AR_F) + (size_t)k * 16384 + reim * 8192;
-        for (int it = 0; it < 16; ++it) { const int t0 = it * 512 + lane * 8; float v[8];
-#pragma unroll
-            for (int e = 0; e < 8; ++e) { const int idx = ((k * (t0 + e)) + reim * 2048) & 8191; v[e] = F_SCALE_LAT * __builtin_amdgcn_cosf((float)idx * (1.0f / 8192.0f)); }
+        float v[8];
+        if (r < 128) {
+            const int e0 = r * 512 + lane * 8, i = e0 >> 8, kk0 = e0 & 255, rp = i >> 7, cp = (i >> 6) & 1, k1 = i & 63;
+#pragma unroll
+            for (int e = 0; e < 8; ++e) { const int kk = kk0 + e, cpi = kk >> 7, re = (kk >> 6) & 1, t1 = kk & 63; const float fr = (float)((k1 * t1) & 63) * (1.0f / 64.0f);
+                float c = (rp == re) ? __builtin_amdgcn_cosf(fr) : -__builtin_amdgcn_sinf(fr); if (rp == 1 && re == 1) c = -c; v[e] = (cp == cpi) ? c : 0.f; }
             u32x4 w; w.x = cvt_pk_bf16(v[0], v[1]); w.y = cvt_pk_bf16(v[2], v[3]); w.z = cvt_pk_bf16(v[4], v[5]); w.w = cvt_pk_bf16(v[6], v[7]);
-            *(u32x4*)(dst + t0) = w; }
+            *(u32x4*)((bf16*)(ws + WS_DA) + e0) = w;
+        } else {
+            const int e0 = (r - 128) * 512 + lane * 8, i = e0 >> 9, kk0 = e0 & 511, cp = i >> 7, k2 = i & 127;
+#pragma unroll
+            for (int e = 0; e < 8; ++e) { const int kk = kk0 + e, cpi = kk >> 8, re = (kk >> 7) & 1, t2 = kk & 127; const float fr = (float)((k2 * t2) & 127) * (1.0f / 128.0f);
+                const float c = re ? __builtin_amdgcn_sinf(fr) : __builtin_amdgcn_cosf(fr); v[e] = (cp == cpi) ? F_SCALE_LAT * c : 0.f; }
+            u32x4 w; w.x = cvt_pk_bf16(v[0], v[1]); w.y = cvt_pk_bf16(v[2], v[3]); w.z = cvt_pk_bf16(v[4], v[5]); w.w = cvt_pk_bf16(v[6], v[7]);
+            *(u32x4*)((bf16*)(ws + WS_DB) + e0) = w;
+        }
         return; }
     r -= IT_F;
     if (r < IT_DC) {
@@ -724,7 +791,7 @@
 }
 constexpr int NWAVES = 8;
 constexpr int RING_BYTES = 131072, LDSCTL_OFF = RING_BYTES, LDS_BYTES = 147456;
-constexpr int NPH = 31;
+constexpr int NPH = 32;
 
 struct Ctx { KArgs a; LAS unsigned char* lds; gu32* ctl; XcdBarrier bar; int tid, lane, wave, vcu, G, gw, NGW, lo, hi; };
 #define PH_IN(k) (C.lo <= (k) && (k) < C.hi)
@@ -735,12 +802,15 @@
     const char* A; const char* B; int mode, G, c;
     __device__ __forceinline__ bool next(int i, pg8::Unit& u) const {
         const int L = i * G + c; u.pm = 0; u.pn = 0;
-        if (mode == 0) { if (L >= 1024) return false; const int b = L >> 9, rem = L & 511, gr = rem >> 5, tt = rem & 31, g = gr >> 1, reim = gr & 1;
-            u.a = A + (size_t)reim * 256 * 256 * 2; u.b = B + ((size_t)(b * SEQ + tt * 256) * D + g * 256) * 2; u.o = (long)(b * D + g * 256) * 16384 + reim * 8192 + tt * 256; return true; }
+        if (mode == 0) { if (L >= 1024) return false; const int b = L >> 9, rem = L & 511, gr = rem & 15, tq = rem >> 4, g = gr >> 1, reim = gr & 1;
+            u.a = A + (size_t)reim * 256 * 256 * 2; u.b = B + ((size_t)(b * SEQ + 4 * tq) * D + g * 256) * 2;
+            u.o = ((((long)(b * 128 + 4 * tq) * 1024 + (g & 3) * 256) * 2 + (g >> 2)) * 2 + reim) * 64; return true; }
         if (mode == 1) { if (L >= 32) return false; const int b = L >> 4, gr = L & 15, g = gr >> 1, reim = gr & 1;
             u.a = A + (size_t)reim * 256 * 256 * 2; u.b = B + ((size_t)(ML + b * CTXL) * D + g * 256) * 2; u.o = (long)(b * D + g * 256) * 512 + reim * 256; return true; }
-        if (mode == 2) { if (L >= 512) return false; const int b = L >> 8; int pm, pn; pg8::tile_of(L & 255, 32, 8, pm, pn);
-            u.a = A + (size_t)pm * 256 * 16384 * 2; u.b = B + (size_t)(b * D + pn * 256) * 16384 * 2; u.o = (long)(b * SEQ + pm * 256) * D + pn * 256; return true; }
+        if (mode == 2) { if (L >= 1024) return false; const int b = L >> 9, cp = L & 511;
+            u.a = A; u.b = B + ((size_t)b * 33554432 + (size_t)cp * 512) * 2; u.o = (long)b * 33554432 + (long)cp * 1024; return true; }
+        if (mode == 3) { if (L >= 512) return false; const int b = L >> 8, k1 = (L >> 2) & 63, cb = L & 3;
+            u.a = A; u.b = B + ((size_t)(b * 64 + k1) * 1024 + cb * 256) * 512 * 2; u.o = (long)(b * SEQ + k1) * D + cb * 256; return true; }
         if (L >= 16) return false; { const int b = L >> 3, pn = L & 7;
             u.a = A; u.b = B + (size_t)(b * D + pn * 256) * 512 * 2; u.o = (long)(ML + b * CTXL) * D + pn * 256; return true; }
     }
@@ -752,10 +822,10 @@
     if (PH_IN(PH0)) { modnorm_phase(XR, XR + (size_t)ML * D, nullptr, H, C.a.in[I_NORMG] + (size_t)(l * 2 + 1) * D, mxl, bl, 1, nM * 256, C.gw, C.NGW, C.lane); PH_SEAM(PH0); }
     if (PH_IN(PH0 + 1)) { const pg8::SchedRC S = pg8::make_rc(H, D, WSP(const bf16, WS_WGU + (size_t)l * 44 * MiB), D, nM, 44, DFF, 128, C.G, (int)blockIdx.x);
         const pg8::EpiSwiGLU E{Gb, DFF};
-        pg8::gemm_phase<pg8::EpiSwiGLU, pg8::SchedRC>(C.lds, pg8::Gemm{D, D, D}, S, E); PH_SEAM(PH0 + 1); }
+        pg8::gemm_phase<pg8::EpiSwiGLU, pg8::SchedRC>(C.lds, pg8::mk_gemm(D, D, D), S, E); PH_SEAM(PH0 + 1); }
     if (PH_IN(PH0 + 2)) { const pg8::SchedRC S = pg8::make_rc(Gb, DFF, WSP(const bf16, WS_WDN + (size_t)l * 22 * MiB), DFF, nM, 8, D, 256, C.G, (int)blockIdx.x);
         const pg8::EpiRes E{XR, l == DEPTH - 1 ? C.a.out : XR, mxl + 5 * D, bl + 5 * D};
-        pg8::gemm_phase<pg8::EpiRes, pg8::SchedRC>(C.lds, pg8::Gemm{DFF, DFF, DFF}, S, E); PH_SEAM(PH0 + 2); }
+        pg8::gemm_phase<pg8::EpiRes, pg8::SchedRC>(C.lds, pg8::mk_gemm(DFF, DFF, DFF), S, E); PH_SEAM(PH0 + 2); }
 }
 
 template <int PH0> __device__ __forceinline__ void attn_block(Ctx& C, int l, int j, bool first, bool ctx_out) {
@@ -764,12 +834,12 @@
     if (PH_IN(PH0)) { modnorm_phase(first ? C.a.in[I_X] : XR, first ? C.a.in[I_CTX] : XR + (size_t)ML * D, first ? XR : nullptr, H, C.a.in[I_NORMG] + (size_t)(l * 2) * D, mxl, bl, 0, MT, C.gw, C.NGW, C.lane); PH_SEAM(PH0); }
     if (PH_IN(PH0 + 1)) { const pg8::SchedRC S = pg8::make_rc(H, D, WSP(const bf16, WS_WQKV + (size_t)j * 12 * MiB), D, 66, 12, NQKV, 256, C.G, (int)blockIdx.x);
         const pg8::EpiBf16<0, false> E{QKV, NQKV, nullptr, 0};
-        pg8::gemm_phase<pg8::EpiBf16<0, false>, pg8::SchedRC>(C.lds, pg8::Gemm{D, D, D}, S, E); PH_SEAM(PH0 + 1); }
+        pg8::gemm_phase<pg8::EpiBf16<0, false>, pg8::SchedRC>(C.lds, pg8::mk_gemm(D, D, D), S, E); PH_SEAM(PH0 + 1); }
     if (PH_IN(PH0 + 2)) { qknorm_rope_phase(QKV, C.a.in[I_QG] + j * HD, C.a.in[I_KG] + j * HD, WSP(const f32x2, WS_ROPE), MT, C.gw, C.NGW, C.lane); PH_SEAM(PH0 + 2); }
     if (PH_IN(PH0 + 3)) { attn::attn_phase(QKV, AO, C.a.in[I_SINK] + j * NH, ctx_out, C.vcu, C.G, (char*)C.lds); PH_SEAM(PH0 + 3); }
     if (PH_IN(PH0 + 4)) { const pg8::SchedRC S = pg8::make_rc(AO, D, WSP(const bf16, WS_WO + (size_t)j * 8 * MiB), D, ctx_out ? 66 : 64, 8, D, 256, C.G, (int)blockIdx.x);
         const pg8::EpiRes E{XR, XR, mxl + 2 * D, bl + 2 * D};
-        pg8::gemm_phase<pg8::EpiRes, pg8::SchedRC>(C.lds, pg8::Gemm{D, D, D}, S, E); PH_SEAM(PH0 + 4); }
+        pg8::gemm_phase<pg8::EpiRes, pg8::SchedRC>(C.lds, pg8::mk_gemm(D, D, D), S, E); PH_SEAM(PH0 + 4); }
 }
 
 __global__ void __launch_bounds__(NWAVES * 64, 2) mega(KArgs args) {
@@ -790,40 +860,46 @@
     ffn_block<6>(C, 0, 66);
     {
         const int l = 1; const float* mxl = WSP(const float, WS_MX) + (size_t)l * 3 * NADA; const float* bl = C.a.in[I_BADA] + (size_t)l * NADA;
-        bf16* XT = WSP(bf16, WS_AR + AR_XT); bf16* XTC = WSP(bf16, WS_AR + AR_XTC); bf16* Fm = WSP(bf16, WS_AR + AR_F); bf16* Y = WSP(bf16, WS_AR + AR_Y);
+        bf16* XA = WSP(bf16, WS_AR + AR_XA); bf16* XB = WSP(bf16, WS_AR + AR_XB); bf16* XTC = WSP(bf16, WS_AR + AR_XTC); bf16* Y = WSP(bf16, WS_AR + AR_Y);
         if (PH_IN(9)) { modnorm_phase(XR, XR + (size_t)ML * D, nullptr, H, C.a.in[I_NORMG] + (size_t)(l * 2) * D, mxl, bl, 0, MT, C.gw, C.NGW, C.lane); PH_SEAM(9); }
         if (PH_IN(10)) {
-            { const SchedF S{(const char*)WSP(bf16, WS_DC2), (const char*)H, 0, C.G, (int)blockIdx.x}; const pg8::EpiBf16<0, false> E{XT, 16384, nullptr, 0};
-              pg8::gemm_phase<pg8::EpiBf16<0, false>, SchedF>(C.lds, pg8::Gemm{256, D, 256}, S, E); }
+            { const SchedF S{(const char*)WSP(bf16, WS_DC2), (const char*)H, 0, C.G, (int)blockIdx.x}; const pg8::EpiF1 E{XA};
+              pg8::Gemm g = pg8::mk_gemm(256, 128 * D, 256); g.bs_log2 = 6; g.ldb_hi = D; g.hsB = 2 * D;
+              pg8::gemm_phase<pg8::EpiF1, SchedF>(C.lds, g, S, E); }
             { const SchedF S{(const char*)WSP(bf16, WS_DC2), (const char*)H, 1, C.G, C.G - 1 - (int)blockIdx.x}; const pg8::EpiBf16<0, false> E{XTC, 512, nullptr, 0};
-              pg8::gemm_phase<pg8::EpiBf16<0, false>, SchedF>(C.lds, pg8::Gemm{256, D, 256}, S, E); }
+              pg8::gemm_phase<pg8::EpiBf16<0, false>, SchedF>(C.lds, pg8::mk_gemm(256, D, 256), S, E); }
             PH_SEAM(10); }
         if (PH_IN(11)) {
-            { const SchedF S{(const char*)Fm, (const char*)XT, 2, C.G, (int)blockIdx.x}; const pg8::EpiBf16<0, false> E{Y, D, nullptr, 0};
-              pg8::gemm_phase<pg8::EpiBf16<0, false>, SchedF>(C.lds, pg8::Gemm{16384, 16384, 16384}, S, E); }
-            { const SchedF S{(const char*)WSP(bf16, WS_FC), (const char*)XTC, 3, C.G, C.G - 1 - (int)blockIdx.x}; const pg8::EpiBf16<0, false> E{Y, D, nullptr, 0};
-              pg8::gemm_phase<pg8::EpiBf16<0, false>, SchedF>(C.lds, pg8::Gemm{512, 512, 512}, S, E); }
+            { const SchedF S{(const char*)WSP(bf16, WS_DA), (const char*)XA, 2, C.G, (int)blockIdx.x}; const pg8::EpiFA E{XB};
+              pg8::Gemm g = pg8::mk_gemm(256, 262144, 256); g.hsB = 256;
+              pg8::gemm_phase<pg8::EpiFA, SchedF>(C.lds, g, S, E); }
+            { const SchedF S{(const char*)WSP(bf16, WS_FC), (const char*)XTC, 4, C.G, C.G - 1 - (int)blockIdx.x}; const pg8::EpiBf16<0, false> E{Y, D, nullptr, 0};
+              pg8::gemm_phase<pg8::EpiBf16<0, false>, SchedF>(C.lds, pg8::mk_gemm(512, 512, 512), S, E); }
             PH_SEAM(11); }
-        if (PH_IN(12)) { const pg8::SchedRC S = pg8::make_rc(Y, D, WSP(const bf16, WS_WF), D, 66, 8, D, 256, C.G, (int)blockIdx.x);
+        if (PH_IN(12)) {
+            const SchedF S{(const char*)WSP(bf16, WS_DB), (const char*)XB, 3, C.G, (int)blockIdx.x}; const pg8::EpiFB E{Y};
+            pg8::gemm_phase<pg8::EpiFB, SchedF>(C.lds, pg8::mk_gemm(512, 512, 512), S, E);
+            PH_SEAM(12); }
+        if (PH_IN(13)) { const pg8::SchedRC S = pg8::make_rc(Y, D, WSP(const bf16, WS_WF), D, 66, 8, D, 256, C.G, (int)blockIdx.x);
             const pg8::EpiRes E{XR, XR, mxl + 2 * D, bl + 2 * D};
-            pg8::gemm_phase<pg8::EpiRes, pg8::SchedRC>(C.lds, pg8::Gemm{D, D, D}, S, E); PH_SEAM(12); }
-    }
-    ffn_block<13>(C, 1, 66);
+            pg8::gemm_phase<pg8::EpiRes, pg8::SchedRC>(C.lds, pg8::mk_gemm(D, D, D), S, E); PH_SEAM(13); }
+    }
+    ffn_block<14>(C, 1, 66);
     {
         const int l = 2; const float* mxl = WSP(const float, WS_MX) + (size_t)l * 3 * NADA; const float* bl = C.a.in[I_BADA] + (size_t)l * NADA;
         bf16* Z = WSP(bf16, WS_AR + AR_Z); float* SSQ = (float*)(C.a.ws + WS_CTL) + CW_SSQ;
-        if (PH_IN(16)) { modnorm_phase(XR, XR + (size_t)ML * D, nullptr, H, C.a.in[I_NORMG] + (size_t)(l * 2) * D, mxl, bl, 0, MT, C.gw, C.NGW, C.lane); PH_SEAM(16); }
-        if (PH_IN(17)) { const pg8::SchedRC S = pg8::make_rc(H, D, WSP(const bf16, WS_WSI), D, 66, 48, 2 * SGH, 256, C.G, (int)blockIdx.x);
+        if (PH_IN(17)) { modnorm_phase(XR, XR + (size_t)ML * D, nullptr, H, C.a.in[I_NORMG] + (size_t)(l * 2) * D, mxl, bl, 0, MT, C.gw, C.NGW, C.lane); PH_SEAM(17); }
+        if (PH_IN(18)) { const pg8::SchedRC S = pg8::make_rc(H, D, WSP(const bf16, WS_WSI), D, 66, 48, 2 * SGH, 256, C.G, (int)blockIdx.x);
             const pg8::EpiBf16<1, true> E{Z, 2 * SGH, SSQ, 24};
-            pg8::gemm_phase<pg8::EpiBf16<1, true>, pg8::SchedRC>(C.lds, pg8::Gemm{D, D, D}, S, E); PH_SEAM(17); }
-        if (PH_IN(18)) { for (int uid = C.vcu; uid < (MT / 128) * 8; uid += C.G) attn::sgu_unit(Z, SSQ, C.a.in[I_WSS], C.a.in[I_BSS], C.a.in[I_SVG], uid >> 3, uid & 7, (char*)C.lds); PH_SEAM(18); }
-        if (PH_IN(19)) { const pg8::SchedRC S = pg8::make_rc(Z, 2 * SGH, WSP(const bf16, WS_WSO), SGH, 66, 8, D, 256, C.G, (int)blockIdx.x);
+            pg8::gemm_phase<pg8::EpiBf16<1, true>, pg8::SchedRC>(C.lds, pg8::mk_gemm(D, D, D), S, E); PH_SEAM(18); }
+        if (PH_IN(19)) { for (int uid = C.vcu; uid < (MT / 128) * 8; uid += C.G) attn::sgu_unit(Z, SSQ, C.a.in[I_WSS], C.a.in[I_BSS], C.a.in[I_SVG], uid >> 3, uid & 7, (char*)C.lds); PH_SEAM(19); }
+        if (PH_IN(20)) { const pg8::SchedRC S = pg8::make_rc(Z, 2 * SGH, WSP(const bf16, WS_WSO), SGH, 66, 8, D, 256, C.G, (int)blockIdx.x);
             const pg8::EpiRes E{XR, XR, mxl + 2 * D, bl + 2 * D};
-            pg8::gemm_phase<pg8::EpiRes, pg8::SchedRC>(C.lds, pg8::Gemm{2 * SGH, SGH, SGH}, S, E); PH_SEAM(19); }
-    }
-    ffn_block<20>(C, 2, 66);
-    attn_block<23>(C, 3, 1, false, false);
-    ffn_block<28>(C, 3, 64);
+            pg8::gemm_phase<pg8::EpiRes, pg8::SchedRC>(C.lds, pg8::mk_gemm(2 * SGH, SGH, SGH), S, E); PH_SEAM(20); }
+    }
+    ffn_block<21>(C, 2, 66);
+    attn_block<24>(C, 3, 1, false, false);
+    ffn_block<29>(C, 3, 64);
 }
 
 extern "C" void kernel_launch(void* const* d_in, const int* in_sizes, int n_in, void* d_out, int out_size, void* d_ws, size_t ws_size, hipStream_t stream) {
```
